# Kernel optimization log

Measured on AMD Instinct MI355X. Metric: run time of the kernel, lower is better.

Reference implementation:

```python
"""Hybrid streaming encoder trunk: one inference step for first-chunk and later-chunk requests.

Each of DEPTH layers: x += W_out [GLA group ; Diff-attention group](RMSNorm(x)), then x += SwiGLU(RMSNorm(x)); final RMSNorm.
One combined input projection per layer feeds both head groups (parallel, Hymba style).
Token mixers are chunk-causal (CHUNK = 64). GLA runs forward in time with per-frame causality.
Differential attention uses the block-causal chunk mask plus a shared T5 relative-position bias.

Inputs:
  x_prompt     (BATCH, SEQ, D_MODEL)        first SEQ frames of BATCH new streams, positions 0..SEQ-1
  x_sample     (DEC_BATCH, DEC_SEQ, D_MODEL) next frames of running streams, positions PAST_LEN..PAST_LEN+DEC_SEQ-1
  cache_diff_k (DEPTH, DEC_BATCH, PAST_LEN, DIFF_HEADS, 2*DIFF_HEAD_DIM)  keys [k1;k2] of the past frames
  cache_diff_v (DEPTH, DEC_BATCH, PAST_LEN, DIFF_HEADS, DIFF_DV)          values of the past frames
  state_gla    (DEPTH, DEC_BATCH, GLA_HEADS, GLA_DK, GLA_DV)              GLA recurrent matrix state
  + weights (see setup_inputs).
Output tuple:
  (y_prompt        (BATCH, SEQ, D_MODEL),
   y_sample        (DEC_BATCH, DEC_SEQ, D_MODEL),
   new_k_prompt    (DEPTH, BATCH, SEQ, DIFF_HEADS, 2*DIFF_HEAD_DIM),
   new_v_prompt    (DEPTH, BATCH, SEQ, DIFF_HEADS, DIFF_DV),
   new_gla_prompt  (DEPTH, BATCH, GLA_HEADS, GLA_DK, GLA_DV),
   new_k_sample    (DEPTH, DEC_BATCH, DEC_SEQ, DIFF_HEADS, 2*DIFF_HEAD_DIM),
   new_v_sample    (DEPTH, DEC_BATCH, DEC_SEQ, DIFF_HEADS, DIFF_DV),
   new_gla_sample  (DEPTH, DEC_BATCH, GLA_HEADS, GLA_DK, GLA_DV))
"""
import math
import jax, jax.numpy as jnp
from jax import lax

D_MODEL = 1024
BATCH = 1
SEQ = 16384
DEPTH = 4
DEC_BATCH = 16
DEC_SEQ = 64
PAST_LEN = 4096

CHUNK = 64
Q_BLOCK = 128
MIX_WIDTH = D_MODEL
GLA_WIDTH = MIX_WIDTH // 2
GLA_HEADS = 4
GLA_DV = GLA_WIDTH // GLA_HEADS
GLA_DK = GLA_DV // 2
GLA_GATE_RANK = 16
GLA_GATE_NORMALIZER = 16.0
DIFF_WIDTH = MIX_WIDTH - GLA_WIDTH
DIFF_HEADS = 4
DIFF_DV = DIFF_WIDTH // DIFF_HEADS
DIFF_HEAD_DIM = DIFF_DV // 2
DIFF_KDIM = 2 * DIFF_HEAD_DIM
T5_BUCKETS = 32
T5_MAX_DIST = 128
D_FF = ((8 * D_MODEL // 3 + 255) // 256) * 256
NEG_INF = -1e30
RMS_EPS = 1e-6
IN_SPLITS = (GLA_HEADS * GLA_DK, GLA_HEADS * GLA_DK, GLA_WIDTH, GLA_WIDTH, GLA_GATE_RANK,
             DIFF_HEADS * DIFF_KDIM, DIFF_HEADS * DIFF_KDIM, DIFF_WIDTH)
D_IN = 2 * GLA_HEADS * GLA_DK + 2 * GLA_WIDTH + GLA_GATE_RANK + 2 * DIFF_HEADS * DIFF_KDIM + DIFF_WIDTH


def split_points():
    pts, acc = [], 0
    for s in IN_SPLITS[:-1]:
        acc += s
        pts.append(acc)
    return pts


def rmsnorm(x, g):
    xf = x.astype(jnp.float32)
    y = xf * lax.rsqrt(jnp.mean(xf * xf, axis=-1, keepdims=True) + RMS_EPS)
    return (y * g.astype(jnp.float32)).astype(x.dtype)


def t5_bucket(rel):
    """Bidirectional T5 bucket of rel = key_pos - query_pos (int32) -> [0, T5_BUCKETS)."""
    nb = T5_BUCKETS // 2
    max_exact = nb // 2
    ret = jnp.where(rel > 0, nb, 0)
    n = jnp.abs(rel)
    nf = jnp.maximum(n, 1).astype(jnp.float32)
    large = max_exact + (jnp.log(nf / max_exact) / math.log(T5_MAX_DIST / max_exact)
                         * (nb - max_exact)).astype(jnp.int32)
    large = jnp.minimum(large, nb - 1)
    return ret + jnp.where(n < max_exact, n, large)


def gla_chunk(S, q, k, v, log_a):
    """One block of the per-frame causal GLA recurrence S_t = diag(a_t) S_{t-1} + k_t^T v_t, o_t = q_t S_t.
    S [B,H,DK,DV]; q,k,log_a [B,L,H,DK]; v [B,L,H,DV]. Returns (S_new, o [B,L,H,DV] float32)."""
    L = q.shape[1]
    b = jnp.cumsum(log_a.astype(jnp.float32), axis=1)
    causal = jnp.tril(jnp.ones((L, L), dtype=bool))
    rel = b[:, :, None] - b[:, None, :]
    decay = jnp.exp(jnp.where(causal[None, :, :, None, None], rel, NEG_INF))
    scores = jnp.einsum('bthd,bshd,btshd->bhts', q, k, decay)
    o_intra = jnp.einsum('bhts,bshv->bthv', scores, v)
    o_inter = jnp.einsum('bthd,bhdv->bthv', q * jnp.exp(b), S)
    b_last = b[:, -1]
    k_dec = k * jnp.exp(b_last[:, None] - b)
    S_new = jnp.exp(b_last)[..., None] * S + jnp.einsum('bshd,bshv->bhdv', k_dec, v)
    return S_new.astype(S.dtype), (o_intra + o_inter).astype(jnp.float32)


def gla_prompt(q, k, v, log_a):
    B, T = q.shape[:2]
    n = T // CHUNK

    def to_chunks(a):
        return jnp.moveaxis(a.reshape(B, n, CHUNK, *a.shape[2:]), 1, 0)

    S0 = jnp.zeros((B, GLA_HEADS, GLA_DK, GLA_DV), jnp.float32)
    S_fin, o = lax.scan(lambda S, c: gla_chunk(S, *c), S0,
                        (to_chunks(q), to_chunks(k), to_chunks(v), to_chunks(log_a)))
    o = jnp.moveaxis(o, 0, 1).reshape(B, T, GLA_HEADS, GLA_DV)
    return o, S_fin


def diff_attend(q, k, v, qpos, kpos, lam, rel_bias):
    """Differential attention. q [B,Q,H,2,d], k [B,K,H,2,d], v [B,K,H,DV] -> [B,Q,H,DV] float32."""
    logits = jnp.einsum('bqhmd,bkhmd->bhmqk', q, k).astype(jnp.float32) * (DIFF_HEAD_DIM ** -0.5)
    bias = jnp.transpose(rel_bias[t5_bucket(kpos[None, :] - qpos[:, None])].astype(jnp.float32), (2, 0, 1))
    allowed = (kpos[None, :] // CHUNK) <= (qpos[:, None] // CHUNK)
    logits = jnp.where(allowed, logits + bias[None, :, None], NEG_INF)
    p = jax.nn.softmax(logits, axis=-1)
    a = p[:, :, 0] - lam * p[:, :, 1]
    return jnp.einsum('bhqk,bkhv->bqhv', a, v.astype(jnp.float32))


def diff_prompt(q, k, v, lam, rel_bias):
    B, T = q.shape[:2]
    nb = T // Q_BLOCK
    qb = jnp.moveaxis(q.reshape(B, nb, Q_BLOCK, *q.shape[2:]), 1, 0)
    starts = jnp.arange(nb, dtype=jnp.int32) * Q_BLOCK
    kpos = jnp.arange(T, dtype=jnp.int32)

    def block(args):
        qblk, s = args
        return diff_attend(qblk, k, v, s + jnp.arange(Q_BLOCK, dtype=jnp.int32), kpos, lam, rel_bias)

    o = lax.map(block, (qb, starts))
    return jnp.moveaxis(o, 0, 1).reshape(B, T, DIFF_HEADS, DIFF_DV)


def run_trunk(x, past_k, past_v, gla_state, w_in, gla_w_alpha2, gla_b_alpha, gla_norm_g,
              diff_lambda, diff_norm_g, w_out, norm_mix_g, norm_ffn_g, w_ffn_in, w_ffn_out,
              final_norm_g, rel_bias):
    """past_k / past_v / gla_state are None for first-chunk requests."""
    B, T, _ = x.shape
    new_k, new_v, new_s = [], [], []
    for l in range(DEPTH):
        xn = rmsnorm(x, norm_mix_g[l])
        gq, gk, gv, gg, glr, dq, dk, dv = jnp.split(xn @ w_in[l], split_points(), axis=-1)
        q = gq.reshape(B, T, GLA_HEADS, GLA_DK) * (GLA_DK ** -0.5)
        k = gk.reshape(B, T, GLA_HEADS, GLA_DK)
        v = gv.reshape(B, T, GLA_HEADS, GLA_DV)
        z = (glr @ gla_w_alpha2[l] + gla_b_alpha[l]).astype(jnp.float32)
        log_a = (jax.nn.log_sigmoid(z) / GLA_GATE_NORMALIZER).reshape(B, T, GLA_HEADS, GLA_DK)
        if gla_state is None:
            o_gla, s_fin = gla_prompt(q, k, v, log_a)
        else:
            s_fin, o_gla = gla_chunk(gla_state[l], q, k, v, log_a)
        o_gla = rmsnorm(o_gla, gla_norm_g[l]).reshape(B, T, GLA_WIDTH) * jax.nn.silu(gg.astype(jnp.float32))
        lam_init = 0.8 - 0.6 * math.exp(-0.3 * l)
        lp = diff_lambda[l].astype(jnp.float32)
        lam = jnp.exp(jnp.sum(lp[0] * lp[1])) - jnp.exp(jnp.sum(lp[2] * lp[3])) + lam_init
        qd = dq.reshape(B, T, DIFF_HEADS, 2, DIFF_HEAD_DIM)
        kd = dk.reshape(B, T, DIFF_HEADS, 2, DIFF_HEAD_DIM)
        vd = dv.reshape(B, T, DIFF_HEADS, DIFF_DV)
        if past_k is None:
            o_diff = diff_prompt(qd, kd, vd, lam, rel_bias)
        else:
            P = past_k.shape[2]
            k_all = jnp.concatenate([past_k[l].reshape(B, P, DIFF_HEADS, 2, DIFF_HEAD_DIM), kd], axis=1)
            v_all = jnp.concatenate([past_v[l], vd], axis=1)
            qpos = P + jnp.arange(T, dtype=jnp.int32)
            kpos = jnp.arange(P + T, dtype=jnp.int32)
            o_diff = diff_attend(qd, k_all, v_all, qpos, kpos, lam, rel_bias)
        o_diff = rmsnorm(o_diff, diff_norm_g[l]).reshape(B, T, DIFF_WIDTH) * (1.0 - lam_init)
        x = x + jnp.concatenate([o_gla, o_diff], axis=-1).astype(x.dtype) @ w_out[l]
        hn = rmsnorm(x, norm_ffn_g[l])
        gate, up = jnp.split(hn @ w_ffn_in[l], 2, axis=-1)
        x = x + (jax.nn.silu(gate) * up) @ w_ffn_out[l]
        new_k.append(dk.reshape(B, T, DIFF_HEADS, DIFF_KDIM))
        new_v.append(vd)
        new_s.append(s_fin)
    y = rmsnorm(x, final_norm_g)
    return y, jnp.stack(new_k), jnp.stack(new_v), jnp.stack(new_s)


def setup_inputs(seed: int = 0) -> dict:
    key = jax.random.key(seed)
    ks = jax.random.split(key, 18)
    f32 = jnp.float32

    def nrm(k, shape, scale):
        return jax.random.normal(k, shape, f32) * scale

    return {
        'x_prompt': nrm(ks[0], (BATCH, SEQ, D_MODEL), 1.0),
        'x_sample': nrm(ks[1], (DEC_BATCH, DEC_SEQ, D_MODEL), 1.0),
        'cache_diff_k': nrm(ks[2], (DEPTH, DEC_BATCH, PAST_LEN, DIFF_HEADS, DIFF_KDIM), 1.0),
        'cache_diff_v': nrm(ks[3], (DEPTH, DEC_BATCH, PAST_LEN, DIFF_HEADS, DIFF_DV), 1.0),
        'state_gla': nrm(ks[4], (DEPTH, DEC_BATCH, GLA_HEADS, GLA_DK, GLA_DV), 0.5),
        'w_in': nrm(ks[5], (DEPTH, D_MODEL, D_IN), D_MODEL ** -0.5),
        'gla_w_alpha2': nrm(ks[6], (DEPTH, GLA_GATE_RANK, GLA_HEADS * GLA_DK), GLA_GATE_RANK ** -0.5),
        'gla_b_alpha': nrm(ks[7], (DEPTH, GLA_HEADS * GLA_DK), 0.1),
        'gla_norm_g': 1.0 + nrm(ks[8], (DEPTH, GLA_DV), 0.02),
        'diff_lambda': nrm(ks[9], (DEPTH, 4, DIFF_HEAD_DIM), 0.1),
        'diff_norm_g': 1.0 + nrm(ks[10], (DEPTH, DIFF_DV), 0.02),
        'w_out': nrm(ks[11], (DEPTH, MIX_WIDTH, D_MODEL), MIX_WIDTH ** -0.5),
        'norm_mix_g': 1.0 + nrm(ks[12], (DEPTH, D_MODEL), 0.02),
        'norm_ffn_g': 1.0 + nrm(ks[13], (DEPTH, D_MODEL), 0.02),
        'w_ffn_in': nrm(ks[14], (DEPTH, D_MODEL, 2 * D_FF), D_MODEL ** -0.5),
        'w_ffn_out': nrm(ks[15], (DEPTH, D_FF, D_MODEL), D_FF ** -0.5),
        'final_norm_g': 1.0 + nrm(ks[16], (D_MODEL,), 0.02),
        'rel_bias': nrm(ks[17], (T5_BUCKETS, DIFF_HEADS), 0.5),
    }


def reference(x_prompt, x_sample, cache_diff_k, cache_diff_v, state_gla, w_in, gla_w_alpha2,
              gla_b_alpha, gla_norm_g, diff_lambda, diff_norm_g, w_out, norm_mix_g, norm_ffn_g,
              w_ffn_in, w_ffn_out, final_norm_g, rel_bias):
    y_prompt, new_k_prompt, new_v_prompt, new_gla_prompt = run_trunk(
        x_prompt, None, None, None, w_in, gla_w_alpha2, gla_b_alpha, gla_norm_g, diff_lambda,
        diff_norm_g, w_out, norm_mix_g, norm_ffn_g, w_ffn_in, w_ffn_out, final_norm_g, rel_bias)
    y_sample, new_k_sample, new_v_sample, new_gla_sample = run_trunk(
        x_sample, cache_diff_k, cache_diff_v, state_gla, w_in, gla_w_alpha2, gla_b_alpha, gla_norm_g,
        diff_lambda, diff_norm_g, w_out, norm_mix_g, norm_ffn_g, w_ffn_in, w_ffn_out, final_norm_g, rel_bias)
    return (y_prompt, y_sample, new_k_prompt, new_v_prompt, new_gla_prompt,
            new_k_sample, new_v_sample, new_gla_sample)
```

## Files before the change

### kernel.hip

```cpp
#include <hip/hip_runtime.h>
#include <cstdio>
#include <cstdint>
namespace pg8 {
#define PG8_LAS __attribute__((address_space(3)))
typedef unsigned short bf16_t;
typedef short bf16x8 __attribute__((ext_vector_type(8)));
typedef float f32x4 __attribute__((ext_vector_type(4)));
typedef unsigned u32x4 __attribute__((ext_vector_type(4)));
constexpr int BM = 256, BK = 64, HALF = 128, HTB = HALF * BK * 2  , STAGE_BYTES = 8 * HTB, NXCD = 8, WGM = 8;

__host__ __device__ __forceinline__ int lds_byte(int r, int c) { const int st = (r >> 4) * 2 + (c >> 5), rr = r & 15, cc = c & 31, ob = rr * 64 + cc * 2; return st * 1024 + (ob ^ (((ob >> 9) & 1) << 5)); }
__host__ __device__ __forceinline__ void stage_rc(int b, int& R, int& C) { const int st = b / 1024, sb = b % 1024, swz = sb ^ (((sb >> 9) & 1) << 5); R = (st >> 1) * 16 + swz / 64; C = (st & 1) * 32 + (swz % 64) / 2; }
__host__ __device__ __forceinline__ int perm32(int rho) { const int n = rho >> 4, i = rho & 15; return 8 * (i >> 2) + 4 * n + (i & 3); }

struct Unit { int pm, pn; };
struct Gemm { const bf16_t* A; const bf16_t* Bt; int M, N, K; };

struct StaticOrder {
    int nM, nN, nwg, G, c;
    __host__ __device__ void init(int M, int N, int G_, int c_) { nM = M / BM; nN = N / BM; nwg = nM * nN; G = G_; c = c_; }
    __host__ __device__ bool next(int i, Unit& u) const {
        const long L = (long)i * G + c; if (L >= nwg) return false;
        int wgid = (int)L; { const int q = nwg / NXCD, r = nwg % NXCD, xcd = wgid % NXCD, off = wgid / NXCD; wgid = (xcd < r ? xcd * (q + 1) : r * (q + 1) + (xcd - r) * q) + off; }
        const int nig = WGM * nN, gid = wgid / nig, fm = gid * WGM, gsz = (nM - fm) < WGM ? (nM - fm) : WGM;
        u.pm = fm + ((wgid % nig) % gsz); u.pn = (wgid % nig) / gsz; return true;
    }
    __device__ __forceinline__ void a_ready(const Unit&) const {}
    __device__ __forceinline__ void done(const Unit&) const {}
};

__device__ __forceinline__ unsigned cvt_pk_bf16(float lo, float hi) { unsigned r; asm volatile("v_cvt_pk_bf16_f32 %0, %1, %2" : "=v"(r) : "v"(lo), "v"(hi)); return r; }
__device__ __forceinline__ float silu_f(float v) { return v * __builtin_amdgcn_rcpf(1.f + __expf(-v)); }
__device__ __forceinline__ float logsig_f(float z) { return fminf(z, 0.f) - log1pf(__expf(-fabsf(z))); }

__device__ __forceinline__ float row_rstd(const float* rsq, int row) {
    const f32x4* p = (const f32x4*)(rsq + (size_t)row * 16); const f32x4 a = p[0], b = p[1], c = p[2], d = p[3];
    const float s = ((a[0] + a[1]) + (a[2] + a[3])) + ((b[0] + b[1]) + (b[2] + b[3])) + (((c[0] + c[1]) + (c[2] + c[3])) + ((d[0] + d[1]) + (d[2] + d[3])));
    return 1.f / sqrtf(s * (1.f / 1024.f) + 1e-6f);
}
constexpr int IN_N = 3328;
constexpr int PROMPT_ROWS = 16384;

struct EpiIn {
    static constexpr bool PERM = true, AFTER_DRAIN = false;
    unsigned char* ws; float* out; int layer;
    size_t act_off, loga_off;
    const PG8_LAS float* rstd;
    __device__ __forceinline__ void operator()(const f32x4 (&acc)[2][2][4][2], const Unit& u, int wr, int wc, int fr, int fq, int ui) const {
        const int row0 = u.pm * BM + wr * 64 + fr; const int pn = u.pn; const int cl0 = wc * 32 + 8 * fq;
        float* fo = nullptr; int fld = 512;
        if (pn == 2) { fo = (float*)(ws + loga_off) + (size_t)row0 * 256 + cl0; fld = 256; }
        else if (pn >= 9) { const bool samp = (u.pm >= PROMPT_ROWS / BM); const bool isv = (pn >= 11);
            const size_t b = samp ? (isv ? (size_t)87162880 : (size_t)85065728) + (size_t)layer * 524288 : (isv ? (size_t)51380224 : (size_t)17825792) + (size_t)layer * 8388608;
            fo = out + b + (size_t)(row0 - (samp ? PROMPT_ROWS : 0)) * 512 + ((pn - 9) & 1) * 256 + cl0; }
        bf16_t* ab = (bf16_t*)(ws + act_off) + (size_t)row0 * IN_N + pn * BM + cl0;
        const float qsc = (pn == 7 || pn == 8) ? 0.18033688011112042f : 1.f;
#pragma unroll
        for (int ai = 0; ai < 2; ++ai)
#pragma unroll
            for (int m = 0; m < 4; ++m) { const size_t ro = (size_t)(ai * HALF + m * 16);
                const float rs = rstd[ui * BM + wr * 64 + fr + ai * HALF + m * 16] * qsc;
#pragma unroll
                for (int bj = 0; bj < 2; ++bj) { f32x4 v0 = acc[ai][bj][m][0] * rs, v1 = acc[ai][bj][m][1] * rs;
                    u32x4 w; w.x = cvt_pk_bf16(v0[0], v0[1]); w.y = cvt_pk_bf16(v0[2], v0[3]); w.z = cvt_pk_bf16(v1[0], v1[1]); w.w = cvt_pk_bf16(v1[2], v1[3]);
                    *(u32x4*)(ab + ro * IN_N + bj * HALF) = w;
                    if (fo) { *(f32x4*)(fo + ro * fld + bj * HALF) = v0; *(f32x4*)(fo + ro * fld + bj * HALF + 4) = v1; } } }
    }
};

struct EpiSwi {
    static constexpr bool PERM = true, AFTER_DRAIN = false;
    bf16_t* H; int ldh; const PG8_LAS float* rstd;
    __device__ __forceinline__ void operator()(const f32x4 (&acc)[2][2][4][2], const Unit& u, int wr, int wc, int fr, int fq, int ui) const {
        const int row0 = u.pm * BM + wr * 64 + fr; bf16_t* hb = H + (size_t)row0 * ldh + u.pn * HALF + wc * 32 + 8 * fq;
#pragma unroll
        for (int ai = 0; ai < 2; ++ai)
#pragma unroll
            for (int m = 0; m < 4; ++m) { const float rs = rstd[ui * BM + wr * 64 + fr + ai * HALF + m * 16];
                const f32x4 g0 = acc[ai][0][m][0] * rs, g1 = acc[ai][0][m][1] * rs, u0 = acc[ai][1][m][0] * rs, u1 = acc[ai][1][m][1] * rs;
                u32x4 w; w.x = cvt_pk_bf16(silu_f(g0[0]) * u0[0], silu_f(g0[1]) * u0[1]); w.y = cvt_pk_bf16(silu_f(g0[2]) * u0[2], silu_f(g0[3]) * u0[3]);
                w.z = cvt_pk_bf16(silu_f(g1[0]) * u1[0], silu_f(g1[1]) * u1[1]); w.w = cvt_pk_bf16(silu_f(g1[2]) * u1[2], silu_f(g1[3]) * u1[3]);
                *(u32x4*)(hb + (size_t)(ai * HALF + m * 16) * ldh) = w; }
    }
};

struct EpiRes {
    static constexpr bool PERM = true, AFTER_DRAIN = false;
    const float* srcp; const float* srcs; float* dst; bf16_t* xb; float* rowsq;
    __device__ __forceinline__ void operator()(const f32x4 (&acc)[2][2][4][2], const Unit& u, int wr, int wc, int fr, int fq, int ui) const {
        const int row0 = u.pm * BM + wr * 64 + fr; const int c0 = u.pn * BM + wc * 32 + 8 * fq;
        const bool samp = (u.pm >= PROMPT_ROWS / BM);
        const float* sb = (samp ? srcs + (size_t)(row0 - PROMPT_ROWS) * 1024 : srcp + (size_t)row0 * 1024) + c0;
        float* db = dst + (size_t)row0 * 1024 + c0; bf16_t* xbb = xb + (size_t)row0 * 1024 + c0;
#pragma unroll
        for (int ai = 0; ai < 2; ++ai)
#pragma unroll
            for (int m = 0; m < 4; ++m) { const size_t ro = (size_t)(ai * HALF + m * 16) * 1024; float sq = 0.f;
#pragma unroll
                for (int bj = 0; bj < 2; ++bj) { const f32x4 s0 = *(const f32x4*)(sb + ro + bj * HALF), s1 = *(const f32x4*)(sb + ro + bj * HALF + 4);
                    const f32x4 v0 = s0 + acc[ai][bj][m][0], v1 = s1 + acc[ai][bj][m][1];
                    *(f32x4*)(db + ro + bj * HALF) = v0; *(f32x4*)(db + ro + bj * HALF + 4) = v1;
                    sq += (v0[0] * v0[0] + v0[1] * v0[1]) + (v0[2] * v0[2] + v0[3] * v0[3]) + (v1[0] * v1[0] + v1[1] * v1[1]) + (v1[2] * v1[2] + v1[3] * v1[3]);
                    u32x4 w; w.x = cvt_pk_bf16(v0[0], v0[1]); w.y = cvt_pk_bf16(v0[2], v0[3]); w.z = cvt_pk_bf16(v1[0], v1[1]); w.w = cvt_pk_bf16(v1[2], v1[3]);
                    *(u32x4*)(xbb + ro + bj * HALF) = w; }
                sq += __shfl_xor(sq, 16); sq += __shfl_xor(sq, 32);
                if (fq == 0) rowsq[(size_t)(row0 + ai * HALF + m * 16) * 16 + u.pn * 4 + wc] = sq;
                if (m & 1) asm volatile("" ::: "memory"); }
    }
};
template <class Epi, class Sched, bool ALIGN_EPI = false, bool SP2 = false>
__device__ __forceinline__ void gemm_phase(PG8_LAS unsigned char* lds, const Gemm g, const Sched& S, const Epi& E) {
    int tid_ = threadIdx.x; asm volatile("" : "+v"(tid_));
    const int tid = tid_, wid = __builtin_amdgcn_readfirstlane(tid >> 6), lane = tid & 63, wr = wid >> 2, wc = wid & 3, fr = lane & 15, fq = lane >> 4;
    const int K = g.K, nt = K / BK;
    unsigned voffA[2], voffB[2];
#pragma unroll
    for (int i = 0; i < 2; ++i) { int R, C; stage_rc(tid * 16 + i * 8192, R, C); const int Rb = Epi::PERM ? ((R & ~31) + perm32(R & 31)) : R;
        voffA[i] = (unsigned)(R * K + C) * 2u; voffB[i] = (unsigned)(Rb * K + C) * 2u; }
    const size_t kstep = (size_t)(BK * 2);
    const size_t hstep = (size_t)HALF * K * 2;
    const size_t tstep = 2 * hstep;
    const unsigned ldsw = (unsigned)wid * 1024u;
    const int aoff = lds_byte(wr * 64 + fr, fq * 8), boff = lds_byte(wc * 32 + fr, fq * 8);
#define PG8_SA(b, h) (((b) * 2 + (h)) * HTB)
#define PG8_SB(b, h) ((4 + (b) * 2 + (h)) * HTB)
#define PG8_STAGE(bufoff, gbase, voff) do { _Pragma("unroll") for (int _i = 0; _i < 2; ++_i) \
        __builtin_amdgcn_global_load_lds((const unsigned*)((const char*)(gbase) + (voff)[_i]), (PG8_LAS unsigned*)(lds + (bufoff) + ldsw + _i * 8192), 16, 0, 0); } while (0)
#define PG8_LDA(dst, b, h) do { _Pragma("unroll") for (int m = 0; m < 4; ++m) _Pragma("unroll") for (int k = 0; k < 2; ++k) dst[m][k] = *(const PG8_LAS bf16x8*)(lds + PG8_SA(b, h) + aoff + m * 2048 + k * 1024); } while (0)
#define PG8_LDB(dst, b, h) do { _Pragma("unroll") for (int n = 0; n < 2; ++n) _Pragma("unroll") for (int k = 0; k < 2; ++k) dst[n][k] = *(const PG8_LAS bf16x8*)(lds + PG8_SB(b, h) + boff + n * 2048 + k * 1024); } while (0)
#define PG8_MMA(ai, bj, At, Bt) do { __builtin_amdgcn_s_setprio(1); _Pragma("unroll") for (int m = 0; m < 4; ++m) _Pragma("unroll") for (int n = 0; n < 2; ++n) _Pragma("unroll") for (int k = 0; k < 2; ++k) \
        acc[ai][bj][m][n] = __builtin_amdgcn_mfma_f32_16x16x32_bf16(Bt[n][k], At[m][k], acc[ai][bj][m][n], 0, 0, 0); __builtin_amdgcn_s_setprio(0); } while (0)
#define PG8_WAIT_V(n) asm volatile("s_waitcnt vmcnt(" #n ")" ::: "memory")
#define PG8_WAIT_L(n) asm volatile("s_waitcnt lgkmcnt(" #n ")" ::: "memory")
#define PG8_BAR __builtin_amdgcn_s_barrier()
#define PG8_SCHED __builtin_amdgcn_sched_barrier(0)
    Unit cur, nxt; int ui = 0;
    if (!S.next(0, cur)) return;
    f32x4 acc[2][2][4][2];
#pragma unroll
    for (int a = 0; a < 2; ++a)
#pragma unroll
        for (int b = 0; b < 2; ++b)
#pragma unroll
            for (int m = 0; m < 4; ++m)
#pragma unroll
                for (int n = 0; n < 2; ++n) acc[a][b][m][n] = (f32x4){0.f, 0.f, 0.f, 0.f};
    bf16x8 At[4][2], B0[2][2], B1[2][2];
    const char* cA = (const char*)g.A + (size_t)cur.pm * tstep; const char* cB = (const char*)g.Bt + (size_t)cur.pn * tstep;
    S.a_ready(cur);
    if constexpr (SP2) {
        PG8_STAGE(PG8_SB(0, 0), cB, voffB); PG8_STAGE(PG8_SB(0, 1), cB + hstep, voffB); PG8_STAGE(PG8_SA(0, 0), cA, voffA); PG8_STAGE(PG8_SA(0, 1), cA + hstep, voffA);
        if (wr == 1) PG8_BAR;
        PG8_WAIT_V(2); PG8_BAR;
        PG8_STAGE(PG8_SB(1, 0), cB + kstep, voffB); PG8_STAGE(PG8_SA(1, 0), cA + kstep, voffA); PG8_STAGE(PG8_SB(1, 1), cB + hstep + kstep, voffB);
        PG8_WAIT_V(6); PG8_BAR;
    } else {
        PG8_STAGE(PG8_SB(0, 0), cB, voffB); PG8_STAGE(PG8_SA(0, 0), cA, voffA); PG8_STAGE(PG8_SB(0, 1), cB + hstep, voffB); PG8_STAGE(PG8_SA(0, 1), cA + hstep, voffA);
        if (wr == 1) PG8_BAR;
        PG8_WAIT_V(4); PG8_BAR;
        PG8_STAGE(PG8_SB(1, 0), cB + kstep, voffB); PG8_STAGE(PG8_SA(1, 0), cA + kstep, voffA); PG8_STAGE(PG8_SB(1, 1), cB + hstep + kstep, voffB);
        PG8_WAIT_V(6); PG8_BAR;
    }
    for (;;) {
        const bool has_next = S.next(ui + 1, nxt);
        const char* nA = has_next ? (const char*)g.A + (size_t)nxt.pm * tstep : cA; const char* nB = has_next ? (const char*)g.Bt + (size_t)nxt.pn * tstep : cB;
        for (int t = 0; t < nt; t += 2) {
            const bool last = (t == nt - 2);
            const char* a1 = cA + (size_t)(t + 1) * kstep;
            const char* a2 = last ? nA : cA + (size_t)(t + 2) * kstep; const char* b2 = last ? nB : cB + (size_t)(t + 2) * kstep;
            const char* a3 = a2 + kstep; const char* b3 = b2 + kstep;
            if (last && has_next) S.a_ready(nxt);
            if constexpr (SP2) {
            PG8_LDB(B0, 0, 0); PG8_LDB(B1, 0, 1); PG8_SCHED; PG8_LDA(At, 0, 0); PG8_STAGE(PG8_SA(1, 1), a1 + hstep, voffA);
            PG8_WAIT_V(8); PG8_WAIT_L(0); PG8_BAR; PG8_MMA(0, 0, At, B0); PG8_MMA(0, 1, At, B1); PG8_BAR; PG8_SCHED;
            PG8_LDA(At, 0, 1); PG8_STAGE(PG8_SB(0, 0), b2, voffB); PG8_STAGE(PG8_SB(0, 1), b2 + hstep, voffB); PG8_STAGE(PG8_SA(0, 0), a2, voffA);
            PG8_WAIT_V(8); PG8_WAIT_L(0); PG8_BAR; PG8_MMA(1, 0, At, B0); PG8_MMA(1, 1, At, B1); PG8_BAR; PG8_SCHED;
            PG8_LDB(B0, 1, 0); PG8_LDB(B1, 1, 1); PG8_SCHED; PG8_LDA(At, 1, 0); PG8_STAGE(PG8_SA(0, 1), a2 + hstep, voffA);
            PG8_WAIT_V(8); PG8_WAIT_L(0); PG8_BAR; PG8_MMA(0, 0, At, B0); PG8_MMA(0, 1, At, B1); PG8_BAR; PG8_SCHED;
            PG8_LDA(At, 1, 1); PG8_STAGE(PG8_SB(1, 0), b3, voffB); PG8_STAGE(PG8_SB(1, 1), b3 + hstep, voffB); PG8_STAGE(PG8_SA(1, 0), a3, voffA);
            PG8_WAIT_V(8); PG8_WAIT_L(0); PG8_BAR; PG8_MMA(1, 0, At, B0); PG8_MMA(1, 1, At, B1); PG8_BAR; PG8_SCHED;
            } else {
            PG8_LDB(B0, 0, 0); PG8_SCHED; PG8_LDA(At, 0, 0); PG8_STAGE(PG8_SA(1, 1), a1 + hstep, voffA);
            PG8_WAIT_L(8); PG8_BAR; PG8_WAIT_L(0); PG8_MMA(0, 0, At, B0); PG8_BAR; PG8_SCHED;
            PG8_LDB(B1, 0, 1); PG8_STAGE(PG8_SB(0, 0), b2, voffB);
            PG8_BAR; PG8_WAIT_L(0); PG8_MMA(0, 1, At, B1); PG8_BAR;
            PG8_LDA(At, 0, 1); PG8_STAGE(PG8_SA(0, 0), a2, voffA);
            PG8_BAR; PG8_WAIT_L(0); PG8_MMA(1, 0, At, B0); PG8_BAR; PG8_SCHED;
            PG8_STAGE(PG8_SB(0, 1), b2 + hstep, voffB);
            PG8_WAIT_V(6); PG8_BAR; PG8_MMA(1, 1, At, B1); PG8_BAR;
            PG8_LDB(B0, 1, 0); PG8_SCHED; PG8_LDA(At, 1, 0); PG8_STAGE(PG8_SA(0, 1), a2 + hstep, voffA);
            PG8_WAIT_L(8); PG8_BAR; PG8_WAIT_L(0); PG8_MMA(0, 0, At, B0); PG8_BAR; PG8_SCHED;
            PG8_LDB(B1, 1, 1); PG8_STAGE(PG8_SB(1, 0), b3, voffB);
            PG8_BAR; PG8_WAIT_L(0); PG8_MMA(0, 1, At, B1); PG8_BAR;
            PG8_LDA(At, 1, 1); PG8_STAGE(PG8_SA(1, 0), a3, voffA);
            PG8_BAR; PG8_WAIT_L(0); PG8_MMA(1, 0, At, B0); PG8_BAR; PG8_SCHED;
            PG8_STAGE(PG8_SB(1, 1), b3 + hstep, voffB);
            PG8_WAIT_V(6); PG8_BAR; PG8_MMA(1, 1, At, B1); PG8_BAR;
            }
        }
        if constexpr (ALIGN_EPI) { if (wr == 0) PG8_BAR; }
        if constexpr (!Epi::AFTER_DRAIN) { E(acc, cur, wr, wc, fr, fq, ui); S.done(cur); }
        if (!has_next) break;
#pragma unroll
        for (int a = 0; a < 2; ++a)
#pragma unroll
            for (int b = 0; b < 2; ++b)
#pragma unroll
                for (int m = 0; m < 4; ++m)
#pragma unroll
                    for (int n = 0; n < 2; ++n) acc[a][b][m][n] = (f32x4){0.f, 0.f, 0.f, 0.f};
        cur = nxt; cA = nA; cB = nB; ++ui;
        if constexpr (ALIGN_EPI) { if (wr == 1) PG8_BAR; }
    }
    PG8_WAIT_V(0);
    if constexpr (!ALIGN_EPI) { if (wr == 0) PG8_BAR; }
    PG8_BAR;
    if constexpr (Epi::AFTER_DRAIN) { E.fused(acc, cur, wr, wc, fr, fq, lds, wid, lane); S.done(cur); }
#undef PG8_SA
#undef PG8_SB
#undef PG8_STAGE
#undef PG8_LDA
#undef PG8_LDB
#undef PG8_MMA
#undef PG8_WAIT_V
#undef PG8_WAIT_L
#undef PG8_BAR
#undef PG8_SCHED
}
}
constexpr int NWAVES = 8;
constexpr int DM = 1024, SEQ = 16384, DEPTH = 4, DECB = 16, DECS = 64, PAST = 4096;
constexpr int M = SEQ + DECB * DECS;
constexpr int NIN = pg8::IN_N;
constexpr int DFF = 2816, NF1 = 2 * DFF;
constexpr int WIN_ORIG = 3088;
constexpr int NCHUNK = M / 64;
constexpr int NPCH = SEQ / 64;
constexpr float RMS_EPS = 1e-6f;
constexpr size_t OY = 0, OK_P = 17825792, OV_P = 51380224, OG_P = 84934656, OK_S = 85065728, OV_S = 87162880, OG_S = 89260032, OUT_TOTAL = 91357184;

constexpr size_t MiB = 1u << 20;
constexpr size_t WS_CTL = 0, CTL_ZERO_BYTES = 1 * MiB;
constexpr size_t WS_W = 2 * MiB, W_LAYER = 25 * MiB;
constexpr size_t WO_IN = 0, WO_OUT = 6815744, WO_F1 = WO_OUT + 2 * MiB, WO_F2 = WO_F1 + 11 * MiB;
static_assert(WO_F2 + (size_t)DM * DFF * 2 == W_LAYER, "weight map");
constexpr size_t WS_X = 104 * MiB;
constexpr size_t WS_XN = 172 * MiB;
constexpr size_t WS_ACT = 206 * MiB;
constexpr size_t WS_MIX = 317 * MiB;
constexpr size_t WS_H = 351 * MiB;
constexpr size_t WS_LOGA = 445 * MiB;
constexpr size_t WS_U = 462 * MiB;
constexpr size_t WS_D = 496 * MiB;
constexpr size_t WS_SC = 497 * MiB;
constexpr size_t WS_OI = 529 * MiB;
constexpr size_t WS_QT = 563 * MiB;
constexpr size_t WS_RSQ = 576 * MiB;
constexpr size_t WS_END = 588 * MiB;
static_assert(WS_X + (size_t)M * DM * 4 <= WS_XN && WS_XN + (size_t)M * DM * 2 <= WS_ACT && WS_ACT + (size_t)M * NIN * 2 <= WS_MIX && WS_MIX + (size_t)M * DM * 2 <= WS_H &&
              WS_H + (size_t)M * DFF * 2 <= WS_LOGA && WS_LOGA + (size_t)M * 256 * 4 <= WS_U && WS_U + (size_t)NCHUNK * 4 * 64 * 128 * 4 <= WS_D && WS_D + (size_t)NCHUNK * 4 * 64 * 4 <= WS_SC &&
              WS_SC + (size_t)NPCH * 4 * 64 * 128 * 4 <= WS_OI && WS_OI + (size_t)M * 512 * 4 <= WS_QT && WS_QT + (size_t)M * 256 * 2 <= WS_RSQ && WS_RSQ + (size_t)9 * M * 64 <= WS_END, "d_ws map");
constexpr int CW_TMO = 0, CW_CODE = 1;
constexpr int CW_BAR = 4096;
constexpr int CW_QUEUE = 16384;

constexpr int RING_OFF = 0, RING_BYTES = 131072;
constexpr int LDSCTL_OFF = RING_BYTES, MISC_OFF = LDSCTL_OFF + 320;
constexpr int LDS_BYTES = 147456;

#define GAS __attribute__((address_space(1)))
#define LAS __attribute__((address_space(3)))
typedef unsigned short bf16;
typedef unsigned v4u __attribute__((ext_vector_type(4)));
typedef unsigned v2u __attribute__((ext_vector_type(2)));
typedef float f32x4 __attribute__((ext_vector_type(4)));
typedef float f32x16 __attribute__((ext_vector_type(16)));
typedef short bf16x8 __attribute__((ext_vector_type(8)));
typedef short s16x4 __attribute__((ext_vector_type(4)));
typedef GAS unsigned gu32;
#define RLX_AGENT __ATOMIC_RELAXED, __HIP_MEMORY_SCOPE_AGENT
#define LDS_WAIT() asm volatile("s_waitcnt lgkmcnt(0)" ::: "memory")
#define VM_WAIT() asm volatile("s_waitcnt vmcnt(0)" ::: "memory")
__device__ __forceinline__ unsigned f2bf(float f) { unsigned u = __builtin_bit_cast(unsigned, f); return (u + 0x7fffu + ((u >> 16) & 1u)) >> 16; }
__device__ __forceinline__ unsigned pk2(float lo, float hi) { return f2bf(lo) | (f2bf(hi) << 16); }
__device__ __forceinline__ float bf2f(unsigned short b) { return __builtin_bit_cast(float, (unsigned)b << 16); }
__device__ __forceinline__ float wave_sum(float v) {
#pragma unroll
    for (int o = 1; o < 64; o <<= 1) v += __shfl_xor(v, o);
    return v;
}
#define XB_TMO      128
#define XB_XCNT(j)  (256  + 64 * (j))
#define XB_XSUB(j)  (1280 + 64 * (j))
#define XB_XGEN(j)  (2304 + 64 * (j))
#define XB_TOP      3328
#define XB_TOPGEN   3392
#define XCD_BAR_WORDS 3456
#define XB_SPIN_CAP (1u << 18)

__device__ __forceinline__ unsigned xb_ld(unsigned* p)              { return __hip_atomic_load(p, __ATOMIC_RELAXED, __HIP_MEMORY_SCOPE_AGENT); }
__device__ __forceinline__ unsigned xb_add(unsigned* p, unsigned v) { return __hip_atomic_fetch_add(p, v, __ATOMIC_RELAXED, __HIP_MEMORY_SCOPE_AGENT); }
__device__ __forceinline__ unsigned xb_xcc_id() { return (unsigned)__builtin_amdgcn_s_getreg((3 << 11) | 20) & 0xFu; }
#define XB_SPIN(cond, bar) do { unsigned _sp = 0; while (cond) { __builtin_amdgcn_s_sleep(1); \
    if ((++_sp & 255u) == 0u) { if (xb_ld(&(bar)[XB_TMO])) break; if (_sp > XB_SPIN_CAP) { atomicAdd(&(bar)[XB_TMO], 1u); break; } } } } while (0)

struct XcdBarrier {
    unsigned* bar; unsigned x;
    volatile LAS unsigned* st;
};

__device__ __forceinline__ XcdBarrier xcd_barrier_post(unsigned* bar, volatile LAS unsigned* st) {
    XcdBarrier b; b.bar = bar; b.x = xb_xcc_id(); b.st = st;
    if (threadIdx.x == 0) (void)xb_add(&bar[XB_XCNT(b.x)], 1u);
    return b;
}
__device__ __forceinline__ void xcd_barrier_complete(unsigned* bar, unsigned x, unsigned& nloc, unsigned& nx) {
    const unsigned G = gridDim.x * gridDim.y * gridDim.z;
    unsigned sum, cnt, mine, sp = 0u;
    for (;;) {
        sum = 0u; cnt = 0u; mine = 0u;
#pragma unroll
        for (unsigned j = 0; j < 16; ++j) { const unsigned c = xb_ld(&bar[XB_XCNT(j)]); sum += c; cnt += (c > 0u) ? 1u : 0u; mine = (j == x) ? c : mine; }
        if (sum == G) break;
        __builtin_amdgcn_s_sleep(1);
        if ((++sp & 255u) == 0u) { if (xb_ld(&bar[XB_TMO])) break; if (sp > XB_SPIN_CAP) { atomicAdd(&bar[XB_TMO], 1u); break; } }
    }
    nloc = mine > 0u ? mine : 1u; nx = cnt > 0u ? cnt : 1u;
}

__device__ __forceinline__ void xcd_barrier(const XcdBarrier& b) {
    asm volatile("s_waitcnt vmcnt(0)" ::: "memory");
    __syncthreads();
    if (threadIdx.x == 0) {
        unsigned* bar = b.bar;
        __builtin_amdgcn_s_waitcnt(0);
        unsigned nloc = b.st[0], nx = b.st[1];
        if (nloc == 0u) { xcd_barrier_complete(bar, b.x, nloc, nx); b.st[0] = nloc; b.st[1] = nx; }
        const unsigned old = xb_add(&bar[XB_XSUB(b.x)], 1u);
        const unsigned gen = old / nloc;
        if (old + 1u == (gen + 1u) * nloc) {
            __builtin_amdgcn_fence(__ATOMIC_RELEASE, "agent");
            asm volatile("s_waitcnt vmcnt(0)" ::: "memory");
            const unsigned og = xb_add(&bar[XB_TOP], 1u);
            const unsigned tg = og / nx;
            if (og + 1u == (tg + 1u) * nx) xb_add(&bar[XB_TOPGEN], 1u);
            else XB_SPIN(xb_ld(&bar[XB_TOPGEN]) == tg, bar);
            __builtin_amdgcn_fence(__ATOMIC_ACQUIRE, "agent");
            xb_add(&bar[XB_XGEN(b.x)], 1u);
            asm volatile("s_waitcnt vmcnt(0)" ::: "memory");
        } else {
            XB_SPIN(xb_ld(&bar[XB_XGEN(b.x)]) == gen, bar);
            __builtin_amdgcn_fence(__ATOMIC_ACQUIRE, "agent");
            asm volatile("s_waitcnt vmcnt(0)" ::: "memory");
        }
    }
    __syncthreads();
}
struct Frame {
    LAS unsigned char* lds;
};
__device__ __forceinline__ int grid_n() { return (int)gridDim.x; }
__device__ __forceinline__ int vcu_id() { const int G = (int)gridDim.x, bx = (int)blockIdx.x; return (G % 8 == 0) ? (bx % 8) * (G / 8) + bx / 8 : bx; }
__device__ __forceinline__ int fresh_tid() { int t = threadIdx.x; asm volatile("" : "+v"(t)); return t; }

__device__ __forceinline__ void tr_store(LAS float* scr, bf16* WT, int K, int dstrow0, int k0, int lane) {
    LDS_WAIT(); asm volatile("" ::: "memory");
    const int c = lane & 7;
#pragma unroll
    for (int j = 0; j < 4; ++j) { const int n = (lane >> 3) + 8 * j; const LAS float* s = scr + (8 * c) * 33 + n;
        v4u o; o.x = pk2(s[0 * 33], s[1 * 33]); o.y = pk2(s[2 * 33], s[3 * 33]); o.z = pk2(s[4 * 33], s[5 * 33]); o.w = pk2(s[6 * 33], s[7 * 33]);
        *(GAS v4u*)(WT + (size_t)(dstrow0 + n) * K + k0 + 8 * c) = o; }
    LDS_WAIT(); asm volatile("" ::: "memory");
}
__device__ __forceinline__ void tr_item(const float* W, int ld, int K, int srccol0, bf16* WT, int dstrow0, int k0, LAS float* scr, int lane, const float* gk) {
    const int ks = lane >> 3, nq = (lane & 7) * 4; f32x4 v[8];
#pragma unroll
    for (int i = 0; i < 8; ++i) v[i] = *(const f32x4*)(W + (size_t)(k0 + 8 * i + ks) * ld + srccol0 + nq);
#pragma unroll
    for (int i = 0; i < 8; ++i) { const int kk = 8 * i + ks; f32x4 x = v[i]; if (gk) x = x * gk[k0 + kk];
        LAS float* d = scr + kk * 33 + nq; d[0] = x[0]; d[1] = x[1]; d[2] = x[2]; d[3] = x[3]; }
    tr_store(scr, WT, K, dstrow0, k0, lane);
}
__device__ __forceinline__ void tr_item_z(const float* Win, const float* a2, int n0z, bf16* WT, int k0, LAS float* scr, int lane, const float* gk) {
    float av[16];
#pragma unroll
    for (int r = 0; r < 16; ++r) av[r] = a2[r * 256 + n0z + (lane & 31)];
#pragma unroll 8
    for (int i = 0; i < 32; ++i) { const int kk = 2 * i + (lane >> 5); const float* wr_ = Win + (size_t)(k0 + kk) * WIN_ORIG + 1536; float s = 0.f;
#pragma unroll
        for (int r = 0; r < 16; ++r) s = fmaf(wr_[r], av[r], s);
        scr[kk * 33 + (lane & 31)] = s * gk[k0 + kk]; }
    tr_store(scr, WT, DM, 512 + n0z, k0, lane);
}

struct Args { const float* in[18]; float* out; unsigned char* ws; };
constexpr int PTAB_OFF = MISC_OFF + 128;
__device__ __forceinline__ const float* inp(const Frame& F, int i) {
    unsigned off = (unsigned)(PTAB_OFF + 8 * i); asm volatile("" : "+v"(off));
    const volatile LAS unsigned* t = (const volatile LAS unsigned*)(F.lds + off);
    const unsigned lo = __builtin_amdgcn_readfirstlane(t[0]), hi = __builtin_amdgcn_readfirstlane(t[1]);
    return (const float*)(((unsigned long long)hi << 32) | lo);
}
__device__ __forceinline__ float* outp(const Frame& F) { return (float*)inp(F, 18); }
__device__ __forceinline__ unsigned char* wsp(const Frame& F) { return (unsigned char*)inp(F, 19); }

__device__ __forceinline__ void p0_prologue(Frame& F) {
    const int tid_ = fresh_tid(), lane_ = tid_ & 63, wave_ = __builtin_amdgcn_readfirstlane(tid_ >> 6);
    LAS float* scr = (LAS float*)(F.lds + RING_OFF + wave_ * 16384);
    const int gw = vcu_id() * NWAVES + wave_, NGW = grid_n() * NWAVES;
    constexpr int I_IN = 16 * 104, I_OUT = 16 * 32, I_F1 = 16 * 176, I_F2 = 44 * 32, I_L = I_IN + I_OUT + I_F1 + I_F2;
    for (int it = gw; it < DEPTH * I_L; it += NGW) {
        const int l = it / I_L; int r = it % I_L;
        unsigned char* wl = wsp(F) + WS_W + (size_t)l * W_LAYER;
        if (r < I_IN) { const int kb = r / 104, nb = r % 104, n0 = 32 * nb; const float* W = inp(F, 5) + (size_t)l * DM * WIN_ORIG;
            if (n0 >= 512 && n0 < 768) tr_item_z(W, inp(F, 6) + (size_t)l * 16 * 256, n0 - 512, (bf16*)(wl + WO_IN), 64 * kb, scr, lane_, inp(F, 12) + (size_t)l * DM);
            else { const int src = n0 < 512 ? n0 : (n0 < 1792 ? n0 - 256 : n0 - 240); tr_item(W, WIN_ORIG, DM, src, (bf16*)(wl + WO_IN), n0, 64 * kb, scr, lane_, inp(F, 12) + (size_t)l * DM); }
            continue; }
        r -= I_IN;
        if (r < I_OUT) { const int kb = r / 32, nb = r % 32; tr_item(inp(F, 11) + (size_t)l * DM * DM, DM, DM, 32 * nb, (bf16*)(wl + WO_OUT), 32 * nb, 64 * kb, scr, lane_, nullptr); continue; }
        r -= I_OUT;
        if (r < I_F1) { const int kb = r / 176, nb = r % 176, n0 = 32 * nb, pn = n0 >> 8, j = n0 & 255; const int src = j < 128 ? 128 * pn + j : DFF + 128 * pn + (j - 128);
            tr_item(inp(F, 14) + (size_t)l * DM * NF1, NF1, DM, src, (bf16*)(wl + WO_F1), n0, 64 * kb, scr, lane_, inp(F, 13) + (size_t)l * DM); continue; }
        r -= I_F1;
        { const int kb = r / 32, nb = r % 32; tr_item(inp(F, 15) + (size_t)l * DFF * DM, DM, DFF, 32 * nb, (bf16*)(wl + WO_F2), 32 * nb, 64 * kb, scr, lane_, nullptr); }
    }
}

__device__ __forceinline__ void rows_to_bf16_sq(Frame& F, const float* srcp, const float* srcs, bf16* XB, float* rowsq) {
    const int tid_ = fresh_tid(), lane_ = tid_ & 63, wave_ = __builtin_amdgcn_readfirstlane(tid_ >> 6);
    const int gw = vcu_id() * NWAVES + wave_, NGW = grid_n() * NWAVES;
    for (int m = gw; m < M; m += NGW) {
        const float* xrow = m < SEQ ? srcp + (size_t)m * DM : srcs + (size_t)(m - SEQ) * DM;
        const GAS f32x4* xr = (const GAS f32x4*)xrow + lane_;
        f32x4 v[4]; float s = 0.f;
#pragma unroll
        for (int j = 0; j < 4; ++j) { v[j] = xr[64 * j]; s += (v[j].x * v[j].x + v[j].y * v[j].y) + (v[j].z * v[j].z + v[j].w * v[j].w); }
        s = wave_sum(s);
        GAS unsigned long long* o8 = (GAS unsigned long long*)(XB + (size_t)m * DM) + lane_;
#pragma unroll
        for (int j = 0; j < 4; ++j) o8[64 * j] = (unsigned long long)pk2(v[j].x, v[j].y) | ((unsigned long long)pk2(v[j].z, v[j].w) << 32);
        if (lane_ < 16) rowsq[(size_t)m * 16 + lane_] = lane_ == 0 ? s : 0.f;
    }
}
__device__ __forceinline__ void norm_rows_f32(Frame& F, const float* src, const float* g, float* out) {
    const int tid_ = fresh_tid(), lane_ = tid_ & 63, wave_ = __builtin_amdgcn_readfirstlane(tid_ >> 6);
    const int gw = vcu_id() * NWAVES + wave_, NGW = grid_n() * NWAVES;
    f32x4 gv[4];
#pragma unroll
    for (int j = 0; j < 4; ++j) gv[j] = ((const GAS f32x4*)g)[lane_ + 64 * j];
    for (int m = gw; m < M; m += NGW) {
        const GAS f32x4* xr = (const GAS f32x4*)(src + (size_t)m * DM) + lane_;
        f32x4 v[4]; float s = 0.f;
#pragma unroll
        for (int j = 0; j < 4; ++j) { v[j] = xr[64 * j]; s += (v[j].x * v[j].x + v[j].y * v[j].y) + (v[j].z * v[j].z + v[j].w * v[j].w); }
        const float rstd = 1.f / sqrtf(wave_sum(s) * (1.f / DM) + RMS_EPS);
        GAS f32x4* o = (GAS f32x4*)(out + (size_t)m * DM) + lane_;
#pragma unroll
        for (int j = 0; j < 4; ++j) o[64 * j] = v[j] * rstd * gv[j];
    }
}

constexpr int RSTD_OFF = MISC_OFF + 512;
static_assert(RSTD_OFF + 8 * 256 * 4 <= LDS_BYTES, "rstd table");
__device__ __forceinline__ void rstd_prepass(Frame& F, const pg8::StaticOrder& S, const float* rsq) {
    const int tid_ = fresh_tid(); LAS float* tab = (LAS float*)(F.lds + RSTD_OFF);
    for (int idx = tid_; idx < 8 * 256; idx += NWAVES * 64) { pg8::Unit u; if (!S.next(idx >> 8, u)) break; tab[idx] = pg8::row_rstd(rsq, u.pm * 256 + (idx & 255)); }
    __syncthreads();
}

namespace att {
typedef float f32x8 __attribute__((ext_vector_type(8)));
typedef unsigned u32x4 __attribute__((ext_vector_type(4)));
constexpr float THRL = 8.f * 1.4426950408889634f;
constexpr int SHM_V = 16384, SHM_K = 16384;
constexpr int OFF_V = 0, OFF_K = 2 * SHM_V;
constexpr int RK = 0, RV = 3 * SHM_K;
constexpr int OFF_WS = 6 * SHM_K, OFF_TAB = OFF_WS + 2048, TAB_N = 384, OFF_LAM = OFF_TAB + 4 * TAB_N * 4, OFF_G3 = OFF_LAM + 256, OFF_QL = OFF_G3 + 1024, OFF_END = OFF_QL + 4 * 4096;
static_assert(OFF_END <= RING_BYTES, "attention LDS map");
#define KSWZ(row, colB) ((row) * 256 + ((colB) ^ (((row) & 7) << 4)))
#define SBAR() __builtin_amdgcn_sched_barrier(0)
__device__ __forceinline__ int crow(int r, int hi) { return (r & 3) + 8 * (r >> 2) + 4 * hi; }
__device__ __forceinline__ unsigned cvtpk(float lo, float hi) { unsigned r; asm volatile("v_cvt_pk_bf16_f32 %0, %1, %2" : "=v"(r) : "v"(lo), "v"(hi)); return r; }
template <bool F32> struct Stage;
template <> struct Stage<false> { using E = bf16; using T = bf16x8;
  __device__ static __forceinline__ T ld8(const E* p) { return *reinterpret_cast<const bf16x8*>(p); }
  __device__ static __forceinline__ bf16x8 tobf(T x) { return x; } };
template <> struct Stage<true> { using E = float; using T = f32x8;
  __device__ static __forceinline__ T ld8(const E* p) { return *reinterpret_cast<const f32x8*>(p); }
  __device__ static __forceinline__ bf16x8 tobf(T x) { u32x4 w = {cvtpk(x[0], x[1]), cvtpk(x[2], x[3]), cvtpk(x[4], x[5]), cvtpk(x[6], x[7])}; return __builtin_bit_cast(bf16x8, w); } };

__device__ __forceinline__ float rowmax32(const f32x16& p0, const f32x16& p1) {
  float pmax = p0[0];
#pragma unroll
  for (int r = 1; r < 16; ++r) pmax = fmaxf(pmax, p0[r]);
#pragma unroll
  for (int r = 0; r < 16; ++r) pmax = fmaxf(pmax, p1[r]);
  auto rr = __builtin_amdgcn_permlane32_swap(__float_as_uint(pmax), __float_as_uint(pmax), false, false);
  return fmaxf(__uint_as_float(rr[0]), __uint_as_float(rr[1]));
}
__device__ __forceinline__ void partialSM(f32x16& p0, f32x16& p1, float& m_reg, float& mn, float& alpha) {
  const float pmax = rowmax32(p0, p1);
  if (__builtin_expect(__all(pmax - m_reg <= THRL), 1)) { mn = m_reg; alpha = 1.f; }
  else { mn = fmaxf(m_reg, pmax); alpha = __builtin_amdgcn_exp2f(m_reg - mn); m_reg = mn; }
#pragma unroll
  for (int r = 0; r < 16; ++r) p0[r] -= mn;
#pragma unroll
  for (int r = 0; r < 16; ++r) p1[r] -= mn;
#pragma unroll
  for (int r = 0; r < 16; ++r) p0[r] = __builtin_amdgcn_exp2f(p0[r]);
}
__device__ __forceinline__ void finishSM(f32x16& p0, f32x16& p1, float alpha, float& l_reg, bf16x8& pa0, bf16x8& pa1, bf16x8& pa2, bf16x8& pa3) {
#pragma unroll
  for (int r = 0; r < 16; ++r) p1[r] = __builtin_amdgcn_exp2f(p1[r]);
  float ps = 0;
#pragma unroll
  for (int r = 0; r < 16; ++r) ps += p0[r];
#pragma unroll
  for (int r = 0; r < 16; ++r) ps += p1[r];
  { auto rr = __builtin_amdgcn_permlane32_swap(__float_as_uint(ps), __float_as_uint(ps), false, false);
    ps = __uint_as_float(rr[0]) + __uint_as_float(rr[1]); }
  l_reg = l_reg * alpha + ps;
#define PK4(P, BASE, OUT) do { unsigned a0 = cvtpk(P[BASE + 0], P[BASE + 1]), a1 = cvtpk(P[BASE + 2], P[BASE + 3]);   \
    unsigned b0 = cvtpk(P[BASE + 4], P[BASE + 5]), b1 = cvtpk(P[BASE + 6], P[BASE + 7]);                              \
    auto r0 = __builtin_amdgcn_permlane32_swap(a0, b0, false, false); auto r1 = __builtin_amdgcn_permlane32_swap(a1, b1, false, false); \
    u32x4 w = {r0[0], r1[0], r0[1], r1[1]}; OUT = __builtin_bit_cast(bf16x8, w); } while (0)
  PK4(p0, 0, pa0); PK4(p0, 8, pa1); PK4(p1, 0, pa2); PK4(p1, 8, pa3);
#undef PK4
}
template <bool QL>
__device__ __forceinline__ void qkt(f32x16& p0, f32x16& p1, const LAS char* Ks, const bf16x8* qr, const LAS char* ql, int r32, int hi, int g) {
  p0 = f32x16{}; p1 = f32x16{};
#pragma unroll
  for (int d0 = 0; d0 < 4; ++d0) { const int cb = ((g * 4 + d0) * 16 + hi * 8) * 2;
    const bf16x8 b0 = *(const LAS bf16x8*)(Ks + KSWZ(r32, cb));
    const bf16x8 b1 = *(const LAS bf16x8*)(Ks + KSWZ(32 + r32, cb));
    bf16x8 q; if constexpr (QL) q = *(const LAS bf16x8*)(ql + d0 * 1024); else q = qr[d0];
    p0 = __builtin_amdgcn_mfma_f32_32x32x16_bf16(b0, q, p0, 0, 0, 0);
    p1 = __builtin_amdgcn_mfma_f32_32x32x16_bf16(b1, q, p1, 0, 0, 0); }
}
__device__ __forceinline__ int v_st(int k, int c) { const int kk = (k & ~0xC) | ((k & 4) << 1) | ((k & 8) >> 1); return ((kk >> 3) * 4 + (c >> 5)) * 512 + ((kk & 7) * 32 + (c & 31)) * 2; }
__device__ __forceinline__ int v_rd_base(int lane) { return ((lane & 3) << 3) | (((lane >> 2) & 3) << 6) | (((lane >> 4) & 1) << 5) | (((lane >> 5) & 1) << 8); }
constexpr int v_rd_off(int d0, int ks, int half) { return d0 * 512 + ks * 4096 + half * 2048; }
typedef short v4i16_t __attribute__((ext_vector_type(4)));
template <int OFF> __device__ __forceinline__ s16x4 tr_read(const LAS char* vb) {
  return __builtin_bit_cast(s16x4, __builtin_amdgcn_ds_read_tr16_b64_v4i16((LAS v4i16_t*)(vb + OFF)));
}
template <int D0> __device__ __forceinline__ void pv_one(f32x16& od, const LAS char* vb, bf16x8 pa0, bf16x8 pa1, bf16x8 pa2, bf16x8 pa3) {
  const s16x4 l0 = tr_read<v_rd_off(D0, 0, 0)>(vb), h0 = tr_read<v_rd_off(D0, 0, 1)>(vb), l1 = tr_read<v_rd_off(D0, 1, 0)>(vb), h1 = tr_read<v_rd_off(D0, 1, 1)>(vb);
  const s16x4 l2 = tr_read<v_rd_off(D0, 2, 0)>(vb), h2 = tr_read<v_rd_off(D0, 2, 1)>(vb), l3 = tr_read<v_rd_off(D0, 3, 0)>(vb), h3 = tr_read<v_rd_off(D0, 3, 1)>(vb);
#define PK(L, H) (bf16x8){L[0], L[1], L[2], L[3], H[0], H[1], H[2], H[3]}
  od = __builtin_amdgcn_mfma_f32_32x32x16_bf16(pa0, PK(l0, h0), od, 0, 0, 0);
  od = __builtin_amdgcn_mfma_f32_32x32x16_bf16(pa1, PK(l1, h1), od, 0, 0, 0);
  od = __builtin_amdgcn_mfma_f32_32x32x16_bf16(pa2, PK(l2, h2), od, 0, 0, 0);
  od = __builtin_amdgcn_mfma_f32_32x32x16_bf16(pa3, PK(l3, h3), od, 0, 0, 0);
#undef PK
}
__device__ __forceinline__ void pv_d0(f32x16* o, const LAS char* vb, bf16x8 pa0, bf16x8 pa1, bf16x8 pa2, bf16x8 pa3) {
  pv_one<0>(o[0], vb, pa0, pa1, pa2, pa3); pv_one<1>(o[1], vb, pa0, pa1, pa2, pa3); pv_one<2>(o[2], vb, pa0, pa1, pa2, pa3); pv_one<3>(o[3], vb, pa0, pa1, pa2, pa3);
}

__device__ __forceinline__ int t5_bucket(int rel) {
  const int ret = rel > 0 ? 16 : 0; const int n = rel < 0 ? -rel : rel;
  if (n < 8) return ret + n;
  int large = 8 + (31 - __builtin_clz((unsigned)(n * n))) - 6; if (large > 15) large = 15;
  return ret + large;
}
__device__ __forceinline__ void attn_setup(LAS unsigned char* lds, const float* rel_bias, const float* lamp  , int layer) {
  const int tid = fresh_tid();
  LAS float* tab = (LAS float*)(lds + OFF_TAB);
  for (int e = tid; e < 4 * TAB_N; e += 512) { const int h = e / TAB_N, idx = e % TAB_N, rel = idx - 255;
    tab[e] = (rel_bias[t5_bucket(rel) * 4 + h] - rel_bias[15 * 4 + h]) * 1.4426950408889634f; }
  if (tid < 64) { const float a = lamp[tid] * lamp[64 + tid], b = lamp[128 + tid] * lamp[192 + tid];
    const float sa = wave_sum(a), sb = wave_sum(b);
    if (tid == 0) { const float lam_init = 0.8f - 0.6f * expf(-0.3f * (float)layer);
      ((LAS float*)(lds + OFF_LAM))[0] = expf(sa) - expf(sb) + lam_init; ((LAS float*)(lds + OFF_LAM))[1] = 1.f - lam_init; } }
  __syncthreads();
}


__device__ __forceinline__ void glds16(const void* gsrc, unsigned lds_dst) { unsigned keep;
  asm volatile("s_mov_b32 %0, m0\n\ts_mov_b32 m0, %2\n\ts_nop 0\n\tglobal_load_lds_dwordx4 %1, off\n\ts_mov_b32 m0, %0" : "=&s"(keep) : "v"(gsrc), "s"(lds_dst) : "memory"); }
__device__ __forceinline__ void attn_unit_prompt(LAS unsigned char* lds, const bf16* Kg, const bf16* Vg, const bf16* Qrow0, bf16* Orow0, int NT, int qpos0, int h, const float* gnorm) {
  constexpr int LDK = 3328;
  const int tid = fresh_tid(), wid = __builtin_amdgcn_readfirstlane(tid >> 6), lane = tid & 63, r32 = lane & 31, hi = lane >> 5;
  const int g = wid >> 2, rb = wid & 3;
  LAS char* K_lds = (LAS char*)lds + RK; LAS char* V_lds = (LAS char*)lds + RV;
  LAS float* wsf = (LAS float*)(lds + OFF_WS) + wid * 64; LAS float* li_l = wsf; LAS float* al_l = wsf + 32;
  const LAS float* tab = (const LAS float*)(lds + OFF_TAB) + h * TAB_N;
  float mhat = 0.f, l_reg = 0.f; f32x16 o[4] = {}; bf16x8 qr[4];
  f32x16 negm = {};
  const bf16* Qw = Qrow0 + (size_t)(rb * 32 + r32) * 3328 + g * 64 + hi * 8;
#pragma unroll
  for (int d0 = 0; d0 < 4; ++d0) qr[d0] = *reinterpret_cast<const bf16x8*>(Qw + d0 * 16);
  const int qpos = qpos0 + rb * 32 + r32;
  unsigned kso0, vso0;
  { const int row = 8 * wid + (lane >> 4); kso0 = (unsigned)(row * LDK * 2 + (((lane & 15) ^ (row & 7)) << 4));
    const int kk = wid * 8 + ((lane & 31) >> 2), k = (kk & ~0xC) | ((kk & 4) << 1) | ((kk & 8) >> 1), c = (lane >> 5) * 32 + (lane & 3) * 8; vso0 = (unsigned)((k * LDK + c) * 2); }
#define KSO(p_) ((p_) == 0 ? kso0 : kso0 + (unsigned)(4 * LDK * 2) + ((kso0 & 64u) ? (unsigned)-64 : 64u))
#define VSO(p_) (vso0 + (unsigned)((p_) * 128))
  const int pw = wid * 2048; const unsigned kl0 = (unsigned)(uintptr_t)K_lds, vl0 = (unsigned)(uintptr_t)V_lds;
#define DMA_K(t, so) do { const char* kb_ = (const char*)(Kg + (size_t)(t) * 64 * LDK); _Pragma("unroll") for (int p_ = 0; p_ < 2; ++p_) \
    glds16(kb_ + KSO(p_), (unsigned)__builtin_amdgcn_readfirstlane((int)(kl0 + (unsigned)((so) + pw + p_ * 1024)))); } while (0)
#define DMA_V(t, so) do { const char* vb_ = (const char*)(Vg + (size_t)(t) * 64 * LDK); _Pragma("unroll") for (int p_ = 0; p_ < 2; ++p_) \
    glds16(vb_ + VSO(p_), (unsigned)__builtin_amdgcn_readfirstlane((int)(vl0 + (unsigned)((so) + pw + p_ * 1024)))); } while (0)
#define WAITBAR(j) do { if ((j) + 2 < NT) asm volatile("s_waitcnt vmcnt(4)\n\ts_barrier" ::: "memory"); else asm volatile("s_waitcnt vmcnt(0)\n\ts_barrier" ::: "memory"); } while (0)
#define RESC(a) do { if (__any((a) < 1.f)) { if (hi == 0) al_l[r32] = (a); asm volatile("s_waitcnt lgkmcnt(0)" ::: "memory"); \
    _Pragma("unroll") for (int d = 0; d < 4; ++d) _Pragma("unroll") for (int r = 0; r < 16; ++r) o[d][r] *= al_l[crow(r, hi)]; } } while (0)
#define QKT(P0, P1, Ks) do { const LAS char* ks_ = (Ks); _Pragma("unroll") for (int d0 = 0; d0 < 4; ++d0) { const int cb = ((g * 4 + d0) * 16 + hi * 8) * 2; \
      const bf16x8 b0 = *(const LAS bf16x8*)(ks_ + KSWZ(r32, cb)); const bf16x8 b1 = *(const LAS bf16x8*)(ks_ + KSWZ(32 + r32, cb)); \
      if (d0 == 0) { P0 = __builtin_amdgcn_mfma_f32_32x32x16_bf16(b0, qr[0], negm, 0, 0, 0); P1 = __builtin_amdgcn_mfma_f32_32x32x16_bf16(b1, qr[0], negm, 0, 0, 0); } \
      else { P0 = __builtin_amdgcn_mfma_f32_32x32x16_bf16(b0, qr[d0], P0, 0, 0, 0); P1 = __builtin_amdgcn_mfma_f32_32x32x16_bf16(b1, qr[d0], P1, 0, 0, 0); } } } while (0)
#define PARTIAL(P0, P1, AL, FIRST) do { const float rm_ = rowmax32(P0, P1); AL = 1.f; \
    if ((FIRST) || __any(rm_ > THRL)) { const float dl_ = (FIRST) ? rm_ : fmaxf(rm_, 0.f); mhat += dl_; \
      _Pragma("unroll") for (int r = 0; r < 16; ++r) { P0[r] -= dl_; P1[r] -= dl_; } \
      _Pragma("unroll") for (int r = 0; r < 16; ++r) negm[r] = -mhat; \
      if (!(FIRST)) { AL = __builtin_amdgcn_exp2f(-dl_); l_reg *= AL; } } \
    _Pragma("unroll") for (int r = 0; r < 16; ++r) P0[r] = __builtin_amdgcn_exp2f(P0[r]); } while (0)
#define FINISH(P0, P1) do { _Pragma("unroll") for (int r = 0; r < 16; ++r) P1[r] = __builtin_amdgcn_exp2f(P1[r]); \
    { float ps_ = 0.f; _Pragma("unroll") for (int r = 0; r < 16; ++r) ps_ += P0[r]; _Pragma("unroll") for (int r = 0; r < 16; ++r) ps_ += P1[r]; \
      auto rr_ = __builtin_amdgcn_permlane32_swap(__float_as_uint(ps_), __float_as_uint(ps_), false, false); l_reg += __uint_as_float(rr_[0]) + __uint_as_float(rr_[1]); } \
    PK4_(P0, 0, pa0); PK4_(P0, 8, pa1); PK4_(P1, 0, pa2); PK4_(P1, 8, pa3); } while (0)
#define PK4_(P, BASE, OUT) do { unsigned a0 = cvtpk(P[BASE + 0], P[BASE + 1]), a1 = cvtpk(P[BASE + 2], P[BASE + 3]);   \
    unsigned b0 = cvtpk(P[BASE + 4], P[BASE + 5]), b1 = cvtpk(P[BASE + 6], P[BASE + 7]);                              \
    auto r0 = __builtin_amdgcn_permlane32_swap(a0, b0, false, false); auto r1 = __builtin_amdgcn_permlane32_swap(a1, b1, false, false); \
    u32x4 w = {r0[0], r1[0], r0[1], r1[1]}; OUT = __builtin_bit_cast(bf16x8, w); } while (0)
#define PV(vp) do { const LAS char* vp_ = (vp); pv_d0(o, vp_, pa0, pa1, pa2, pa3); } while (0)
#define BIASMASK(P0, P1, j) do { if ((j) >= NT - 4) { const bool msk_ = ((j) == NT - 1 && rb < 2); \
    if (msk_) { _Pragma("unroll") for (int r = 0; r < 16; ++r) { P0[r] = -1e30f; P1[r] = -1e30f; } } \
    else { const int base_ = 64 * (j) - qpos + 255 + 4 * hi; \
      _Pragma("unroll") for (int r = 0; r < 16; ++r) { const int i0_ = base_ + (r & 3) + 8 * (r >> 2); P0[r] += tab[i0_]; P1[r] += tab[i0_ + 32]; } } } } while (0)
#define ROT() do { const int t_ = s0; s0 = s1; s1 = s2; s2 = t_; } while (0)
  const LAS char* vrd = V_lds + v_rd_base(lane);
  f32x16 pA0, pA1, pB0, pB1; float alA = 1.f, alB = 1.f; bf16x8 pa0, pa1, pa2, pa3;
  int s0 = 2 * SHM_K, s1 = 0, s2 = SHM_K;
  asm volatile("s_waitcnt vmcnt(0)" ::: "memory");
  DMA_K(0, 0); DMA_K(1, SHM_K); DMA_V(0, 0);
  WAITBAR(0); DMA_K(2, s0); DMA_V(1, s2);
  QKT(pA0, pA1, K_lds + s1); BIASMASK(pA0, pA1, 0); PARTIAL(pA0, pA1, alA, true);
  ROT();
  for (int j = 1; j + 1 < NT; j += 2) {
    WAITBAR(j); if (j + 2 < NT) DMA_K(j + 2, s0); DMA_V(j + 1, s2);
    QKT(pB0, pB1, K_lds + s1); FINISH(pA0, pA1);
    PV(vrd + s0); BIASMASK(pB0, pB1, j); PARTIAL(pB0, pB1, alB, false); RESC(alB);
    ROT();
    WAITBAR(j + 1); if (j + 3 < NT) DMA_K(j + 3, s0); if (j + 2 < NT) DMA_V(j + 2, s2);
    QKT(pA0, pA1, K_lds + s1); FINISH(pB0, pB1);
    PV(vrd + s0); BIASMASK(pA0, pA1, j + 1); PARTIAL(pA0, pA1, alA, false); RESC(alA);
    ROT();
  }
  WAITBAR(NT - 1);
  QKT(pB0, pB1, K_lds + s1); FINISH(pA0, pA1);
  PV(vrd + s0); BIASMASK(pB0, pB1, NT - 1); PARTIAL(pB0, pB1, alB, false); RESC(alB);
  FINISH(pB0, pB1);
  PV(vrd + s1);
#undef DMA_K
#undef DMA_V
#undef KSO
#undef VSO
#undef WAITBAR
#undef RESC
#undef BIASMASK
#undef ROT
#undef QKT
#undef PARTIAL
#undef FINISH
#undef PK4_
#undef PV
  if (hi == 0) li_l[r32] = l_reg;
  asm volatile("s_waitcnt lgkmcnt(0)" ::: "memory");
  float rli[16];
#pragma unroll
  for (int r = 0; r < 16; ++r) rli[r] = __builtin_amdgcn_rcpf(li_l[crow(r, hi)]);
  __syncthreads();
  LAS float* X = (LAS float*)lds + rb * 4096 + lane;
  if (g == 1) {
#pragma unroll
    for (int r = 0; r < 16; ++r)
#pragma unroll
      for (int d0 = 0; d0 < 4; ++d0) X[(r * 4 + d0) * 64] = o[d0][r] * rli[r];
  }
  __syncthreads();
  if (g == 0) {
    const float lam = ((const LAS float*)(lds + OFF_LAM))[0], osc = ((const LAS float*)(lds + OFF_LAM))[1];
    float ss[16];
#pragma unroll
    for (int r = 0; r < 16; ++r) { float s = 0.f;
#pragma unroll
      for (int d0 = 0; d0 < 4; ++d0) { const float od = o[d0][r] * rli[r] - lam * X[(r * 4 + d0) * 64]; o[d0][r] = od; s += od * od; }
      ss[r] = s; }
#pragma unroll
    for (int r = 0; r < 16; ++r) { float s = ss[r]; s += __shfl_xor(s, 1); s += __shfl_xor(s, 2); s += __shfl_xor(s, 4); s += __shfl_xor(s, 8); s += __shfl_xor(s, 16);
      ss[r] = osc / sqrtf(s * (1.f / 128.f) + RMS_EPS); }
    float gn[4];
#pragma unroll
    for (int d0 = 0; d0 < 4; ++d0) gn[d0] = gnorm[d0 * 32 + r32];
    bf16* Ow = Orow0 + (size_t)(rb * 32) * 1024 + r32;
#pragma unroll
    for (int r = 0; r < 16; ++r) { const int orow = crow(r, hi);
#pragma unroll
      for (int d0 = 0; d0 < 4; ++d0) Ow[(size_t)orow * 1024 + d0 * 32] = (bf16)f2bf(o[d0][r] * ss[r] * gn[d0]); }
  }
  __syncthreads();
}

__device__ __forceinline__ void attn_unit_sample(LAS unsigned char* lds, const float* Kg, const float* Vg, const float* Kl, const float* Vl, const bf16* Qrow0, bf16* Orow0,
                                                 int qpos0, int h, const float* gnorm) {
  using St = Stage<true>; constexpr int LDK = 512, NT = 65;
  const int tid = fresh_tid(), wid = __builtin_amdgcn_readfirstlane(tid >> 6), lane = tid & 63, r32 = lane & 31, hi = lane >> 5;
  const int g = wid & 1, rb = (wid >> 1) & 1; const bool live = wid < 4;
  LAS char* V_lds = (LAS char*)lds + OFF_V; LAS char* K_lds = (LAS char*)lds + OFF_K;
  LAS float* wsf = (LAS float*)(lds + OFF_WS) + wid * 64; LAS float* li_l = wsf; LAS float* al_l = wsf + 32;
  const LAS float* tab = (const LAS float*)(lds + OFF_TAB) + h * TAB_N;
  float l_reg = 0; f32x16 o[4] = {};
#define BARRIER1() asm volatile("s_waitcnt lgkmcnt(0)\n\ts_barrier" ::: "memory")
  if (!live) {
    const int lt = tid - 256, sr = lt >> 4, sc = (lt & 15) * 8;
    typename St::T A[8], B[8];
#define LLOAD(X, t) do { const float* kb_ = (t) < 64 ? Kg + (size_t)(t) * 64 * LDK : Kl; const float* vb_ = (t) < 64 ? Vg + (size_t)(t) * 64 * LDK : Vl; \
      _Pragma("unroll") for (int i_ = 0; i_ < 4; ++i_) { X[i_] = St::ld8(vb_ + (size_t)(sr + 16 * i_) * LDK + sc); X[4 + i_] = St::ld8(kb_ + (size_t)(sr + 16 * i_) * LDK + sc); } } while (0)
#define LWRITE(X, b) do { _Pragma("unroll") for (int i_ = 0; i_ < 4; ++i_) { *(LAS bf16x8*)(V_lds + (b) * SHM_V + v_st(sr + 16 * i_, sc)) = St::tobf(X[i_]); \
      *(LAS bf16x8*)(K_lds + (b) * SHM_K + KSWZ(sr + 16 * i_, sc * 2)) = St::tobf(X[4 + i_]); } } while (0)
    LLOAD(A, 0); LLOAD(B, 1);
    asm volatile("s_waitcnt vmcnt(16)" ::: "memory"); LWRITE(A, 0); BARRIER1();
    for (int t = 0; t < NT; t += 2) {
      if (t + 2 < NT) LLOAD(A, t + 2);
      if (t + 1 < NT) { if (t + 2 < NT) asm volatile("s_waitcnt vmcnt(16)" ::: "memory"); else asm volatile("s_waitcnt vmcnt(0)" ::: "memory"); LWRITE(B, 1); }
      BARRIER1();
      if (t + 1 >= NT) break;
      if (t + 3 < NT) LLOAD(B, t + 3);
      if (t + 2 < NT) { if (t + 3 < NT) asm volatile("s_waitcnt vmcnt(16)" ::: "memory"); else asm volatile("s_waitcnt vmcnt(0)" ::: "memory"); LWRITE(A, 0); }
      BARRIER1();
    }
#undef LLOAD
#undef LWRITE
  } else {
    float m_reg = -1e30f; bf16x8 qr[4];
    const bf16* Qw = Qrow0 + (size_t)(rb * 32 + r32) * 3328 + g * 64 + hi * 8;
#pragma unroll
    for (int d0 = 0; d0 < 4; ++d0) qr[d0] = *reinterpret_cast<const bf16x8*>(Qw + d0 * 16);
    const int qpos = qpos0 + rb * 32 + r32;
    const LAS char* vb0 = V_lds + v_rd_base(lane);
    BARRIER1();
    for (int j = 0; j < NT; ++j) { const int bsel = j & 1;
      f32x16 p0, p1; float mn, al; bf16x8 pa0, pa1, pa2, pa3;
      qkt<false>(p0, p1, K_lds + bsel * SHM_K, qr, nullptr, r32, hi, g);
      if (j >= NT - 3) { const int base_ = 64 * j - qpos + 255 + 4 * hi;
#pragma unroll
        for (int r = 0; r < 16; ++r) { const int i0_ = base_ + (r & 3) + 8 * (r >> 2); p0[r] += tab[i0_]; p1[r] += tab[i0_ + 32]; } }
      partialSM(p0, p1, m_reg, mn, al);
      if (__any(al < 1.f)) { if (hi == 0) al_l[r32] = al; asm volatile("s_waitcnt lgkmcnt(0)" ::: "memory");
#pragma unroll
        for (int d = 0; d < 4; ++d)
#pragma unroll
          for (int r = 0; r < 16; ++r) o[d][r] *= al_l[crow(r, hi)]; }
      finishSM(p0, p1, al, l_reg, pa0, pa1, pa2, pa3);
      pv_d0(o, vb0 + bsel * SHM_V, pa0, pa1, pa2, pa3);
      BARRIER1(); }
  }
#undef BARRIER1
  __syncthreads();
  if (hi == 0) li_l[r32] = l_reg;
  asm volatile("s_waitcnt lgkmcnt(0)" ::: "memory");
  float rli[16];
#pragma unroll
  for (int r = 0; r < 16; ++r) rli[r] = __builtin_amdgcn_rcpf(li_l[crow(r, hi)]);
  LAS float* X = (LAS float*)lds + rb * 4096 + lane;
  if (live && g == 1) {
#pragma unroll
    for (int r = 0; r < 16; ++r)
#pragma unroll
      for (int d0 = 0; d0 < 4; ++d0) X[(r * 4 + d0) * 64] = o[d0][r] * rli[r];
  }
  __syncthreads();
  if (live && g == 0) {
    const float lam = ((const LAS float*)(lds + OFF_LAM))[0], osc = ((const LAS float*)(lds + OFF_LAM))[1];
    float ss[16];
#pragma unroll
    for (int r = 0; r < 16; ++r) { float s = 0.f;
#pragma unroll
      for (int d0 = 0; d0 < 4; ++d0) { const float od = o[d0][r] * rli[r] - lam * X[(r * 4 + d0) * 64]; o[d0][r] = od; s += od * od; }
      ss[r] = s; }
#pragma unroll
    for (int r = 0; r < 16; ++r) { float s = ss[r]; s += __shfl_xor(s, 1); s += __shfl_xor(s, 2); s += __shfl_xor(s, 4); s += __shfl_xor(s, 8); s += __shfl_xor(s, 16);
      ss[r] = osc / sqrtf(s * (1.f / 128.f) + RMS_EPS); }
    float gn[4];
#pragma unroll
    for (int d0 = 0; d0 < 4; ++d0) gn[d0] = gnorm[d0 * 32 + r32];
    bf16* Ow = Orow0 + (size_t)(rb * 32) * 1024 + r32;
#pragma unroll
    for (int r = 0; r < 16; ++r) { const int orow = crow(r, hi);
#pragma unroll
      for (int d0 = 0; d0 < 4; ++d0) Ow[(size_t)orow * 1024 + d0 * 32] = (bf16)f2bf(o[d0][r] * ss[r] * gn[d0]); }
  }
  __syncthreads();
}
#undef KSWZ
#undef SBAR
}

namespace gla {
constexpr int P72 = 72;
constexpr int L_TOT = 0, L_DL = 2048, L_QT = 4096, L_KT = L_QT + 64 * P72 * 2, L_KDT = L_KT + 64 * P72 * 2, L_A = L_KDT + 64 * P72 * 2, L_VT = L_A + 64 * P72 * 2, L_END = L_VT + 128 * P72 * 2;
static_assert(L_END <= RING_BYTES, "gla LDS map");
__device__ __forceinline__ int crow(int r, int hi) { return (r & 3) + 8 * (r >> 2) + 4 * hi; }
__device__ __forceinline__ float logsig(float z) { return fminf(z, 0.f) - __logf(1.f + __expf(-fabsf(z))); }
__device__ __forceinline__ bf16x8 ldsfrag(const LAS unsigned char* img, int row, int k0) { return *(const LAS bf16x8*)(img + (row * P72 + k0) * 2); }

#define G1IN_DECL(p) float p##z[8]; unsigned p##qk[8]; bf16x8 p##v0, p##v1; float p##bal
#define G1IN_ARGS(p) p##z, p##qk, p##v0, p##v1, p##bal
__device__ __forceinline__ void g1_load(float (&z)[8], unsigned (&qk)[8], bf16x8& v0, bf16x8& v1, float& bal, int c, int h, const bf16* ACT, const float* LOGA, const float* balpha) {
    const int tid = fresh_tid(), lane = tid & 63, t0 = 8 * (tid >> 6), row0 = 64 * c;
    bal = balpha[h * 64 + lane];
#pragma unroll
    for (int i = 0; i < 8; ++i) z[i] = LOGA[(size_t)(row0 + t0 + i) * 256 + h * 64 + lane];
#pragma unroll
    for (int i = 0; i < 8; ++i) { const bf16* ap = ACT + (size_t)(row0 + t0 + i) * NIN + h * 64 + lane; qk[i] = (unsigned)ap[0] | ((unsigned)ap[256] << 16); }
    { const int s = tid >> 4, jc = (tid & 15) * 8; v0 = *(const bf16x8*)(ACT + (size_t)(row0 + s) * NIN + 768 + h * 128 + jc); v1 = *(const bf16x8*)(ACT + (size_t)(row0 + 32 + s) * NIN + 768 + h * 128 + jc); }
}
__device__ __forceinline__ void g1_unit(LAS unsigned char* lds, const float (&inz)[8], const unsigned (&inqk)[8], const bf16x8& inv0, const bf16x8& inv1, const float& inbal, int c, int h, int layer,
                                        float* UT, float* Dw, float* OI, bf16* QT, bf16* SCT, const float* state_in  , float* state_out  ) {
    const int tid = fresh_tid(), wid = __builtin_amdgcn_readfirstlane(tid >> 6), lane = tid & 63, r = lane & 31, hh = lane >> 5;
    const int row0 = 64 * c;
    LAS float* TOT = (LAS float*)(lds + L_TOT); LAS float* DL = (LAS float*)(lds + L_DL);
    LAS unsigned char* Qi = lds + L_QT; LAS unsigned char* Ki = lds + L_KT; LAS unsigned char* KDi = lds + L_KDT; LAS unsigned char* Ai = lds + L_A; LAS unsigned char* Vi = lds + L_VT;
    { const int d = lane, tg = wid, t0 = 8 * tg;
      const float bal = inbal;
      float cs[8]; float run = 0.f;
#pragma unroll
      for (int i = 0; i < 8; ++i) { const float z = inz[i] + bal; run += logsig(z) * 0.0625f; cs[i] = run; }
      float qv[8], kv[8];
#pragma unroll
      for (int i = 0; i < 8; ++i) { qv[i] = bf2f((unsigned short)(inqk[i] & 0xffffu)); kv[i] = bf2f((unsigned short)(inqk[i] >> 16)); }
      TOT[tg * 64 + d] = run;
#pragma unroll
      for (int k = 0; k < 2; ++k) { const int ci = tid + 512 * k, s = ci >> 4, jc = (ci & 15) * 8;
        const bf16x8 v = k ? inv1 : inv0;
#pragma unroll
        for (int e = 0; e < 8; ++e) *(LAS short*)(Vi + ((jc + e) * P72 + s) * 2) = v[e]; }
      __syncthreads();
      float off = 0.f, blast = 0.f;
#pragma unroll
      for (int g2 = 0; g2 < 8; ++g2) { const float tv = TOT[g2 * 64 + d]; blast += tv; if (g2 < tg) off += tv; }
      unsigned kd[4];
      float kdf[8];
#pragma unroll
      for (int i = 0; i < 8; ++i) { const float b = off + cs[i]; const float eb = __expf(b);
        const float qt = qv[i] * 0.125f * eb, kt = kv[i] * __expf(-b); kdf[i] = kv[i] * __expf(blast - b);
        const unsigned short qb = (unsigned short)f2bf(qt);
        *(LAS unsigned short*)(Qi + ((t0 + i) * P72 + d) * 2) = qb; *(LAS unsigned short*)(Ki + ((t0 + i) * P72 + d) * 2) = (unsigned short)f2bf(kt);
        QT[(size_t)(row0 + t0 + i) * 256 + h * 64 + d] = qb; }
#pragma unroll
      for (int i = 0; i < 4; ++i) kd[i] = pk2(kdf[2 * i], kdf[2 * i + 1]);
      *(LAS v4u*)(KDi + (d * P72 + t0) * 2) = (v4u){kd[0], kd[1], kd[2], kd[3]};
      if (tg == 0) { const float Dd = __expf(blast); DL[d] = Dd; Dw[(size_t)(c * 4 + h) * 64 + d] = Dd; }
    }
    __syncthreads();
    if (wid < 3) { const int sb = (wid == 2), tb = (wid >= 1); f32x16 acc = {};
#pragma unroll
      for (int kk = 0; kk < 4; ++kk) acc = __builtin_amdgcn_mfma_f32_32x32x16_bf16(ldsfrag(Ki, sb * 32 + r, kk * 16 + 8 * hh), ldsfrag(Qi, tb * 32 + r, kk * 16 + 8 * hh), acc, 0, 0, 0);
      const int t = tb * 32 + r;
#pragma unroll
      for (int q = 0; q < 4; ++q) { const int s0 = sb * 32 + 8 * q + 4 * hh; float v[4];
#pragma unroll
        for (int e = 0; e < 4; ++e) v[e] = (s0 + e <= t) ? acc[4 * q + e] : 0.f;
        *(LAS v2u*)(Ai + (t * P72 + s0) * 2) = (v2u){pk2(v[0], v[1]), pk2(v[2], v[3])}; }
    } else if (wid == 3) {
#pragma unroll
      for (int q = 0; q < 4; ++q) *(LAS v2u*)(Ai + (r * P72 + 32 + 8 * q + 4 * hh) * 2) = (v2u){0u, 0u};
    } else {
      const int jb = wid - 4, j = jb * 32 + r;
#pragma unroll
      for (int db = 0; db < 2; ++db) { f32x16 acc = {};
#pragma unroll
        for (int kk = 0; kk < 4; ++kk) acc = __builtin_amdgcn_mfma_f32_32x32x16_bf16(ldsfrag(KDi, db * 32 + r, kk * 16 + 8 * hh), ldsfrag(Vi, j, kk * 16 + 8 * hh), acc, 0, 0, 0);
        if (c < NPCH) {
#pragma unroll
          for (int q = 0; q < 4; ++q) { const int d0 = db * 32 + 8 * q + 4 * hh;
            *(f32x4*)(UT + ((size_t)(c * 4 + h) * 128 + j) * 64 + d0) = (f32x4){acc[4 * q], acc[4 * q + 1], acc[4 * q + 2], acc[4 * q + 3]}; }
        } else { const int b = c - NPCH; const size_t sbase = (size_t)(b * 4 + h) * 8192;
#pragma unroll
          for (int q = 0; q < 4; ++q) { const int d0 = db * 32 + 8 * q + 4 * hh; float si[4];
#pragma unroll
            for (int e = 0; e < 4; ++e) { si[e] = state_in[sbase + (size_t)(d0 + e) * 128 + j]; state_out[sbase + (size_t)(d0 + e) * 128 + j] = DL[d0 + e] * si[e] + acc[4 * q + e]; }
            *(v2u*)(SCT + ((size_t)(c * 4 + h) * 128 + j) * 64 + d0) = (v2u){pk2(si[0], si[1]), pk2(si[2], si[3])}; }
        }
      }
    }
    __syncthreads();
    { const int jb = wid >> 1, tb = wid & 1; f32x16 acc = {};
#pragma unroll
      for (int kk = 0; kk < 4; ++kk) acc = __builtin_amdgcn_mfma_f32_32x32x16_bf16(ldsfrag(Vi, jb * 32 + r, kk * 16 + 8 * hh), ldsfrag(Ai, tb * 32 + r, kk * 16 + 8 * hh), acc, 0, 0, 0);
      float* op = OI + (size_t)(row0 + tb * 32 + r) * 512 + h * 128 + jb * 32 + 4 * hh;
#pragma unroll
      for (int q = 0; q < 4; ++q) *(f32x4*)(op + 8 * q) = (f32x4){acc[4 * q], acc[4 * q + 1], acc[4 * q + 2], acc[4 * q + 3]}; }
    __syncthreads();
}

__device__ __forceinline__ void g2_group(LAS unsigned char* lds, int eg, const float* UT, const float* Dw, bf16* SCT, float* gout  ) {
    const int tid = fresh_tid(); const int el = tid & 127, seg = tid >> 7; const int e = eg * 128 + el; const int h = e >> 13, j = (e >> 6) & 127, d = e & 63;
    LAS float* PL = (LAS float*)lds;
    const size_t ustride = 4 * 128 * 64, dstride = 4 * 64;
    const float* up = UT + ((size_t)h * 128 + j) * 64 + d + (size_t)(64 * seg) * ustride; const float* dp = Dw + h * 64 + d + (size_t)(64 * seg) * dstride;
    float P = 1.f, L = 0.f;
#pragma unroll 32
    for (int cc = 0; cc < 64; ++cc) { const float Dv = dp[(size_t)cc * dstride], Uv = up[(size_t)cc * ustride]; L = fmaf(Dv, L, Uv); P *= Dv; }
    PL[(seg * 128 + el) * 2] = P; PL[(seg * 128 + el) * 2 + 1] = L;
    __syncthreads();
    float S = 0.f;
    for (int s2 = 0; s2 < seg; ++s2) S = fmaf(PL[(s2 * 128 + el) * 2], S, PL[(s2 * 128 + el) * 2 + 1]);
    bf16* sp = SCT + ((size_t)h * 128 + j) * 64 + d + (size_t)(64 * seg) * ustride;
#pragma unroll 32
    for (int cc = 0; cc < 64; ++cc) { const float Dv = dp[(size_t)cc * dstride], Uv = up[(size_t)cc * ustride]; sp[(size_t)cc * ustride] = (bf16)f2bf(S); S = fmaf(Dv, S, Uv); }
    if (seg == 3) gout[((size_t)h * 64 + d) * 128 + j] = S;
    __syncthreads();
}

__device__ __forceinline__ void g3_unit(LAS float* part, int c, int h, const bf16* ACT, const float* OI, const bf16* QT, const bf16* SCT, const float* gnorm  , bf16* MIX) {
    const int tid = fresh_tid(), wid = __builtin_amdgcn_readfirstlane(tid >> 6), lane = tid & 63, r = lane & 31, hh = lane >> 5;
    const int jb = wid >> 1, tb = wid & 1; const int row = 64 * c + tb * 32 + r;
    f32x16 acc = {};
    const bf16* ap = SCT + ((size_t)(c * 4 + h) * 128 + jb * 32 + r) * 64 + 8 * hh; const bf16* bp = QT + (size_t)row * 256 + h * 64 + 8 * hh;
#pragma unroll
    for (int kk = 0; kk < 4; ++kk) acc = __builtin_amdgcn_mfma_f32_32x32x16_bf16(*(const bf16x8*)(ap + kk * 16), *(const bf16x8*)(bp + kk * 16), acc, 0, 0, 0);
    const int j0 = jb * 32 + 4 * hh;
    const float* oip = OI + (size_t)row * 512 + h * 128 + j0;
    float ss = 0.f;
#pragma unroll
    for (int q = 0; q < 4; ++q) { const f32x4 oi = *(const f32x4*)(oip + 8 * q);
#pragma unroll
      for (int e = 0; e < 4; ++e) { acc[4 * q + e] += oi[e]; ss += acc[4 * q + e] * acc[4 * q + e]; } }
    ss += __shfl_xor(ss, 32);
    if (hh == 0) part[wid * 32 + r] = ss;
    __syncthreads();
    const float tot = part[tb * 32 + r] + part[(tb + 2) * 32 + r] + part[(tb + 4) * 32 + r] + part[(tb + 6) * 32 + r];
    const float rstd = 1.f / sqrtf(tot * (1.f / 128.f) + RMS_EPS);
    const bf16* gp = ACT + (size_t)row * NIN + 1280 + h * 128 + j0; bf16* mp = MIX + (size_t)row * 1024 + h * 128 + j0;
#pragma unroll
    for (int q = 0; q < 4; ++q) { const v2u gg = *(const v2u*)(gp + 8 * q); const f32x4 gn = *(const f32x4*)(gnorm + j0 + 8 * q);
      float gv[4] = {bf2f((unsigned short)(gg.x & 0xffffu)), bf2f((unsigned short)(gg.x >> 16)), bf2f((unsigned short)(gg.y & 0xffffu)), bf2f((unsigned short)(gg.y >> 16))}; float y[4];
#pragma unroll
      for (int e = 0; e < 4; ++e) { const float sg = gv[e] / (1.f + __expf(-gv[e])); y[e] = acc[4 * q + e] * rstd * gn[e] * sg; }
      *(v2u*)(mp + 8 * q) = (v2u){pk2(y[0], y[1]), pk2(y[2], y[3])}; }
    __syncthreads();
}
}

namespace mini {
__device__ __forceinline__ int crow(int r, int hi) { return (r & 3) + 8 * (r >> 2) + 4 * hi; }
template <int K>
__device__ __forceinline__ void piece(LAS unsigned char* lds, int p, const bf16* A  , const bf16* Bt, const float* src  , float* dst  , bf16* xb  , float* rowsq  ) {
    const int tid = fresh_tid(), wid = __builtin_amdgcn_readfirstlane(tid >> 6), lane = tid & 63, r = lane & 31, hh = lane >> 5;
    const int r0 = (p >> 4) * 64, c0 = (p & 15) * 64;
    constexpr int KW = K / 8, NS = KW / 16;
    static_assert(KW % 16 == 0, "K / 8 must be a multiple of 16");
    const bf16* ap = A + (size_t)(r0 + r) * K + wid * KW + 8 * hh; const bf16* bp = Bt + (size_t)(c0 + r) * K + wid * KW + 8 * hh;
    f32x16 acc[2][2] = {};
    constexpr int U = (NS % 11 == 0) ? 11 : 8;
    static_assert(NS % U == 0, "batching");
    for (int kb = 0; kb < NS; kb += U) {
        bf16x8 a0[U], a1[U], b0[U], b1[U];
#pragma unroll
        for (int u = 0; u < U; ++u) { a0[u] = *(const bf16x8*)(ap + (kb + u) * 16); a1[u] = *(const bf16x8*)(ap + (size_t)32 * K + (kb + u) * 16);
                                      b0[u] = *(const bf16x8*)(bp + (kb + u) * 16); b1[u] = *(const bf16x8*)(bp + (size_t)32 * K + (kb + u) * 16); }
#pragma unroll
        for (int u = 0; u < U; ++u) {
            acc[0][0] = __builtin_amdgcn_mfma_f32_32x32x16_bf16(a0[u], b0[u], acc[0][0], 0, 0, 0); acc[0][1] = __builtin_amdgcn_mfma_f32_32x32x16_bf16(a0[u], b1[u], acc[0][1], 0, 0, 0);
            acc[1][0] = __builtin_amdgcn_mfma_f32_32x32x16_bf16(a1[u], b0[u], acc[1][0], 0, 0, 0); acc[1][1] = __builtin_amdgcn_mfma_f32_32x32x16_bf16(a1[u], b1[u], acc[1][1], 0, 0, 0); }
    }
    LAS float* P = (LAS float*)lds;
#pragma unroll
    for (int i = 0; i < 2; ++i)
#pragma unroll
        for (int j = 0; j < 2; ++j)
#pragma unroll
            for (int q = 0; q < 16; ++q) P[(((wid * 2 + i) * 2 + j) * 16 + q) * 64 + lane] = acc[i][j][q];
    __syncthreads();
    float vv[8];
#pragma unroll
    for (int q = 0; q < 8; ++q) { const int e = tid + 512 * q;
        float s = 0.f;
#pragma unroll
        for (int w = 0; w < 8; ++w) s += P[w * 4096 + e];
        const int ln = e & 63, reg = (e >> 6) & 15, j = (e >> 10) & 1, i = e >> 11;
        const int row = r0 + 32 * i + crow(reg, ln >> 5), col = c0 + 32 * j + (ln & 31);
        const float v = src[(size_t)row * 1024 + col] + s;
        dst[(size_t)row * 1024 + col] = v; xb[(size_t)row * 1024 + col] = (bf16)f2bf(v); vv[q] = v; }
#pragma unroll
    for (int q = 0; q < 8; ++q) { if (q & 2) continue;
        float sq = vv[q] * vv[q] + vv[q + 2] * vv[q + 2]; sq += __shfl_xor(sq, 1); sq += __shfl_xor(sq, 2); sq += __shfl_xor(sq, 4); sq += __shfl_xor(sq, 8); sq += __shfl_xor(sq, 16);
        const int e = tid + 512 * q, ln = e & 63, reg = (e >> 6) & 15, i = e >> 11; const int row = r0 + 32 * i + crow(reg, ln >> 5);
        if ((ln & 31) == 0) rowsq[(size_t)row * 16 + (p & 15)] = sq; }
    __syncthreads();
}
}

__global__ void __launch_bounds__(NWAVES * 64, 2) hymba_fwd(Args args) {
    extern __shared__ __attribute__((aligned(16))) unsigned char lds[];
    Frame F;
    F.lds = (LAS unsigned char*)lds;
    for (int u = threadIdx.x; u < (LDS_BYTES - LDSCTL_OFF) / 4; u += NWAVES * 64) ((LAS unsigned*)(F.lds + LDSCTL_OFF))[u] = 0u;
    __syncthreads();
    if (threadIdx.x == 0) { LAS unsigned long long* t = (LAS unsigned long long*)(F.lds + PTAB_OFF);
#pragma unroll
        for (int i = 0; i < 18; ++i) t[i] = (unsigned long long)args.in[i];
        t[18] = (unsigned long long)args.out; t[19] = (unsigned long long)args.ws; }
    __syncthreads();
#define CTL_ ((gu32*)(wsp(F) + WS_CTL))
    (void)xcd_barrier_post((unsigned*)(CTL_ + CW_BAR), (volatile LAS unsigned*)(F.lds + MISC_OFF) + 8);
#define GRID_BAR() do { XcdBarrier b_; b_.bar = (unsigned*)(CTL_ + CW_BAR); b_.x = xb_xcc_id(); b_.st = (volatile LAS unsigned*)(F.lds + MISC_OFF) + 8; xcd_barrier(b_); } while (0)

#define WSB(off) (wsp(F) + (off))
#define X_ ((float*)WSB(WS_X))
#define XN_ ((bf16*)WSB(WS_XN))
#define ACT_ ((bf16*)WSB(WS_ACT))
#define MIX_ ((bf16*)WSB(WS_MIX))
#define HB_ ((bf16*)WSB(WS_H))
#define LOGA_ ((float*)WSB(WS_LOGA))

#ifndef SKIP_P0
    p0_prologue(F);
#endif
    rows_to_bf16_sq(F, inp(F, 0), inp(F, 1), XN_, (float*)WSB(WS_RSQ));
    GRID_BAR();

    for (int l = 0; l < DEPTH; ++l) {
#define WL_ (WSB(WS_W) + (size_t)l * W_LAYER)
#define SRCP_ (l == 0 ? inp(F, 0) : (const float*)X_)
#define SRCS_ (l == 0 ? inp(F, 1) : (const float*)X_ + (size_t)SEQ * DM)
#ifndef SKIP_IN
        { pg8::Gemm g{XN_, (const bf16*)(WL_ + WO_IN), M, NIN, DM}; pg8::StaticOrder S; S.init(M, NIN, grid_n(), (int)blockIdx.x);
          rstd_prepass(F, S, (const float*)WSB(WS_RSQ) + (size_t)(2 * l) * M * 16);
          pg8::EpiIn E{wsp(F), outp(F), l, WS_ACT, WS_LOGA, (const LAS float*)(F.lds + RSTD_OFF)};
          pg8::gemm_phase<pg8::EpiIn, pg8::StaticOrder, true, true>(F.lds + RING_OFF, g, S, E);
#if defined(PROBE_DUP_GEMM) || defined(PROBE_DUP_IN)
          __syncthreads(); pg8::gemm_phase<pg8::EpiIn, pg8::StaticOrder, true, true>(F.lds + RING_OFF, g, S, E);
#endif
        }
#endif
        GRID_BAR();
#ifndef SKIP_G1
        { G1IN_DECL(gA); G1IN_DECL(gB); const int G_ = grid_n(); int u = blockIdx.x; constexpr int NU = NCHUNK * 4;
#define G1_LOAD(gx, uu) gla::g1_load(G1IN_ARGS(gx), (uu) >> 2, (uu) & 3, ACT_, LOGA_, inp(F, 7) + (size_t)l * 256)
#define G1_RUN(gx, uu) gla::g1_unit(F.lds + RING_OFF, G1IN_ARGS(gx), (uu) >> 2, (uu) & 3, l, (float*)WSB(WS_U), (float*)WSB(WS_D), (float*)WSB(WS_OI), (bf16*)WSB(WS_QT), (bf16*)WSB(WS_SC), \
                         inp(F, 4) + (size_t)l * DECB * 4 * 8192, outp(F) + OG_S + (size_t)l * DECB * 4 * 8192)
#define CLAMPU(x) ((x) < NU ? (x) : NU - 1)
          G1_LOAD(gA, CLAMPU(u));
          for (; u < NU; u += 2 * G_) {
            G1_LOAD(gB, CLAMPU(u + G_));
            G1_RUN(gA, u);
            if (u + G_ < NU) { G1_LOAD(gA, CLAMPU(u + 2 * G_)); G1_RUN(gB, u + G_); } }
#undef CLAMPU
#undef G1_LOAD
#undef G1_RUN
        }
#endif
        GRID_BAR();
#ifdef PROBE_DUP_GLA
        for (int rep_ = 0; rep_ < 2; ++rep_)
#endif
        for (int eg = blockIdx.x; eg < 256; eg += grid_n())
#ifndef SKIP_G2
            gla::g2_group(F.lds + RING_OFF, eg, (const float*)WSB(WS_U), (const float*)WSB(WS_D), (bf16*)WSB(WS_SC), outp(F) + OG_P + (size_t)l * 4 * 8192);
#endif
            ;
        GRID_BAR();
        att::attn_setup(F.lds + RING_OFF, inp(F, 17), inp(F, 9) + (size_t)l * 256, l);
#ifdef PROBE_DUP_ATT
        for (int rep = 0; rep < 2; ++rep)
#else
        const int rep = 0;
#endif
        for (int it = 0;; ++it) {
            if (it == 0) __syncthreads();
            volatile LAS int* slot = (volatile LAS int*)(F.lds + MISC_OFF) + 16 + (it & 1);
            if (threadIdx.x == 0) *slot = (int)__hip_atomic_fetch_add((unsigned*)(CTL_ + CW_QUEUE + 64 * (l + 4 * rep)), 1u, __ATOMIC_RELAXED, __HIP_MEMORY_SCOPE_AGENT);
            __syncthreads();
            const int idx = __builtin_amdgcn_readfirstlane(*slot);
            if (idx >= 64 + 512 + NCHUNK * 4) break;
            if (idx < 64) { const int b = idx >> 2, h = idx & 3;
                const float* kc = inp(F, 2) + ((size_t)(l * DECB + b) * PAST) * 512 + h * 128; const float* vc = inp(F, 3) + ((size_t)(l * DECB + b) * PAST) * 512 + h * 128;
                const float* kn = outp(F) + OK_S + ((size_t)(l * DECB + b) * 64) * 512 + h * 128; const float* vn = outp(F) + OV_S + ((size_t)(l * DECB + b) * 64) * 512 + h * 128;
#ifndef SKIP_AS
                att::attn_unit_sample(F.lds + RING_OFF, kc, vc, kn, vn, ACT_ + (size_t)(SEQ + 64 * b) * NIN + 1792 + h * 128, MIX_ + (size_t)(SEQ + 64 * b) * DM + 512 + h * 128,
                                      PAST, h, inp(F, 10) + (size_t)l * 128);
#endif
            } else if (idx < 576) { const int i = idx - 64, u = 127 - (i >> 2), h = i & 3;
#ifndef SKIP_AP
                att::attn_unit_prompt(F.lds + RING_OFF, ACT_ + 2304 + h * 128, ACT_ + 2816 + h * 128, ACT_ + (size_t)(128 * u) * NIN + 1792 + h * 128,
                                      MIX_ + (size_t)(128 * u) * DM + 512 + h * 128, 2 * u + 2, 128 * u, h, inp(F, 10) + (size_t)l * 128);
#endif
            } else { const int i = idx - 576;
#ifndef SKIP_G3
                gla::g3_unit((LAS float*)(F.lds + RING_OFF + att::OFF_G3), i >> 2, i & 3, ACT_, (const float*)WSB(WS_OI), (const bf16*)WSB(WS_QT), (const bf16*)WSB(WS_SC), inp(F, 8) + (size_t)l * 128, MIX_);
#endif
            }
        }
        GRID_BAR();
#ifndef SKIP_OUT
        { pg8::Gemm g{MIX_, (const bf16*)(WL_ + WO_OUT), SEQ, DM, DM}; pg8::StaticOrder S; S.init(SEQ, DM, grid_n(), (int)blockIdx.x);
          pg8::EpiRes E{SRCP_, SRCS_, X_, XN_, (float*)WSB(WS_RSQ) + (size_t)(1 + 2 * l) * M * 16};
          pg8::gemm_phase<pg8::EpiRes, pg8::StaticOrder, true, true>(F.lds + RING_OFF, g, S, E);
#ifdef PROBE_DUP_GEMM
          __syncthreads(); pg8::EpiRes E2{SRCP_, SRCS_, (float*)WSB(WS_H), XN_, (float*)WSB(WS_OI)}; pg8::gemm_phase<pg8::EpiRes, pg8::StaticOrder, true, true>(F.lds + RING_OFF, g, S, E2);
#endif
          __syncthreads();
          for (int p = blockIdx.x; p < 256; p += grid_n())
              mini::piece<DM>(F.lds + RING_OFF, p, MIX_ + (size_t)SEQ * DM, (const bf16*)(WL_ + WO_OUT), SRCS_, X_ + (size_t)SEQ * DM, XN_ + (size_t)SEQ * DM, (float*)WSB(WS_RSQ) + ((size_t)(1 + 2 * l) * M + SEQ) * 16);
        }
#endif
        GRID_BAR();
#ifndef SKIP_F1
        { pg8::Gemm g{XN_, (const bf16*)(WL_ + WO_F1), M, NF1, DM}; pg8::StaticOrder S; S.init(M, NF1, grid_n(), (int)blockIdx.x);
          rstd_prepass(F, S, (const float*)WSB(WS_RSQ) + (size_t)(1 + 2 * l) * M * 16);
          pg8::EpiSwi E{HB_, DFF, (const LAS float*)(F.lds + RSTD_OFF)};
          pg8::gemm_phase<pg8::EpiSwi, pg8::StaticOrder, true, true>(F.lds + RING_OFF, g, S, E);
#if defined(PROBE_DUP_GEMM) || defined(PROBE_DUP_F1)
          __syncthreads(); pg8::gemm_phase<pg8::EpiSwi, pg8::StaticOrder, true, true>(F.lds + RING_OFF, g, S, E);
#endif
        }
#endif
        GRID_BAR();
#ifndef SKIP_F2
        { pg8::Gemm g{HB_, (const bf16*)(WL_ + WO_F2), SEQ, DM, DFF}; pg8::StaticOrder S; S.init(SEQ, DM, grid_n(), (int)blockIdx.x);
          pg8::EpiRes E{X_, X_ + (size_t)SEQ * DM, X_, XN_, (float*)WSB(WS_RSQ) + (size_t)(2 + 2 * l) * M * 16};
#ifdef PROBE_DUP_GEMM
          { pg8::EpiRes E2{X_, X_ + (size_t)SEQ * DM, (float*)WSB(WS_ACT), XN_, (float*)WSB(WS_OI)}; pg8::gemm_phase<pg8::EpiRes, pg8::StaticOrder, true, true>(F.lds + RING_OFF, g, S, E2); __syncthreads(); }
#endif
          pg8::gemm_phase<pg8::EpiRes, pg8::StaticOrder, true, true>(F.lds + RING_OFF, g, S, E);
          __syncthreads();
          for (int p = blockIdx.x; p < 256; p += grid_n())
              mini::piece<DFF>(F.lds + RING_OFF, p, HB_ + (size_t)SEQ * DFF, (const bf16*)(WL_ + WO_F2), X_ + (size_t)SEQ * DM, X_ + (size_t)SEQ * DM, XN_ + (size_t)SEQ * DM, (float*)WSB(WS_RSQ) + ((size_t)(2 + 2 * l) * M + SEQ) * 16);
        }
#endif
        GRID_BAR();
    }
    norm_rows_f32(F, X_, inp(F, 16), outp(F) + OY);
}

extern "C" void kernel_launch(void* const* d_in, const int* in_sizes, int n_in, void* d_out, int out_size, void* d_ws, size_t ws_size, hipStream_t stream) {
    static int grid = 0;
    if (grid == 0) {
        if (n_in != 18 || (size_t)out_size != OUT_TOTAL || ws_size < WS_END) { fprintf(stderr, "kernel_launch: shape mismatch n_in %d out %d ws %zu\n", n_in, out_size, ws_size); grid = -1; return; }
        int dev = 0, cus = 0, per_cu = 0;
        if (hipGetDevice(&dev) != hipSuccess || hipDeviceGetAttribute(&cus, hipDeviceAttributeMultiprocessorCount, dev) != hipSuccess) { grid = -1; return; }
        if (hipFuncSetAttribute((const void*)hymba_fwd, hipFuncAttributeMaxDynamicSharedMemorySize, LDS_BYTES) != hipSuccess) { fprintf(stderr, "kernel_launch: hipFuncSetAttribute failed\n"); grid = -1; return; }
        if (hipOccupancyMaxActiveBlocksPerMultiprocessor(&per_cu, (const void*)hymba_fwd, NWAVES * 64, LDS_BYTES) != hipSuccess || per_cu < 1)
            fprintf(stderr, "kernel_launch: occupancy query reports %d\n", per_cu);
        (void)hipGetLastError();
        grid = cus;
    }
    if (grid < 0) return;
    if (hipMemsetAsync((char*)d_ws + WS_CTL, 0, CTL_ZERO_BYTES, stream) != hipSuccess) return;
    Args a{};
    for (int i = 0; i < 18; ++i) a.in[i] = (const float*)d_in[i];
    a.out = (float*)d_out; a.ws = (unsigned char*)d_ws;
    hipLaunchKernelGGL(hymba_fwd, dim3(grid), dim3(NWAVES * 64), LDS_BYTES, stream, a);
    const hipError_t le = hipPeekAtLastError();
    if (le != hipSuccess) fprintf(stderr, "kernel_launch: launch failed: %s\n", hipGetErrorName(le));
}
```

Before: 5.019 ms.

## Keep residual stream in bf16, restructure diff-attention softmax and PV pipeline

The fp32 residual copy X is dropped and the bf16 normalized-input buffer now serves as the residual stream, read back and accumulated in bf16. Several GLA intermediates (U, OI) also drop to bf16. In the attention kernel, the row-sum is computed with an extra MFMA against a ones vector, and the running max is folded into QK^T through an extra MFMA term. V is quad-buffered with interleaved fragment loads. Probe macros are added. The goal is to cut memory traffic and VALU work, at the cost of residual precision loss across layers.

```diff
diff --git a/kernel.hip b/kernel.hip
--- a/kernel.hip
+++ b/kernel.hip
@@ -38,6 +38,9 @@
     const float s = ((a[0] + a[1]) + (a[2] + a[3])) + ((b[0] + b[1]) + (b[2] + b[3])) + (((c[0] + c[1]) + (c[2] + c[3])) + ((d[0] + d[1]) + (d[2] + d[3])));
     return 1.f / sqrtf(s * (1.f / 1024.f) + 1e-6f);
 }
+#ifndef EPI_REP
+#define EPI_REP 1
+#endif
 constexpr int IN_N = 3328;
 constexpr int PROMPT_ROWS = 16384;
 
@@ -54,6 +57,7 @@
             const size_t b = samp ? (isv ? (size_t)87162880 : (size_t)85065728) + (size_t)layer * 524288 : (isv ? (size_t)51380224 : (size_t)17825792) + (size_t)layer * 8388608;
             fo = out + b + (size_t)(row0 - (samp ? PROMPT_ROWS : 0)) * 512 + ((pn - 9) & 1) * 256 + cl0; }
         bf16_t* ab = (bf16_t*)(ws + act_off) + (size_t)row0 * IN_N + pn * BM + cl0;
+        for (int rep_ = 0; rep_ < EPI_REP; ++rep_) { asm volatile("" ::: "memory");
         const float qsc = (pn == 7 || pn == 8) ? 0.18033688011112042f : 1.f;
 #pragma unroll
         for (int ai = 0; ai < 2; ++ai)
@@ -63,8 +67,9 @@
 #pragma unroll
                 for (int bj = 0; bj < 2; ++bj) { f32x4 v0 = acc[ai][bj][m][0] * rs, v1 = acc[ai][bj][m][1] * rs;
                     u32x4 w; w.x = cvt_pk_bf16(v0[0], v0[1]); w.y = cvt_pk_bf16(v0[2], v0[3]); w.z = cvt_pk_bf16(v1[0], v1[1]); w.w = cvt_pk_bf16(v1[2], v1[3]);
-                    *(u32x4*)(ab + ro * IN_N + bj * HALF) = w;
+                    if (pn != 2) *(u32x4*)(ab + ro * IN_N + bj * HALF) = w;
                     if (fo) { *(f32x4*)(fo + ro * fld + bj * HALF) = v0; *(f32x4*)(fo + ro * fld + bj * HALF + 4) = v1; } } }
+        }
     }
 };
 
@@ -73,6 +78,7 @@
     bf16_t* H; int ldh; const PG8_LAS float* rstd;
     __device__ __forceinline__ void operator()(const f32x4 (&acc)[2][2][4][2], const Unit& u, int wr, int wc, int fr, int fq, int ui) const {
         const int row0 = u.pm * BM + wr * 64 + fr; bf16_t* hb = H + (size_t)row0 * ldh + u.pn * HALF + wc * 32 + 8 * fq;
+        for (int rep_ = 0; rep_ < EPI_REP; ++rep_) { asm volatile("" ::: "memory");
 #pragma unroll
         for (int ai = 0; ai < 2; ++ai)
 #pragma unroll
@@ -81,25 +87,27 @@
                 u32x4 w; w.x = cvt_pk_bf16(silu_f(g0[0]) * u0[0], silu_f(g0[1]) * u0[1]); w.y = cvt_pk_bf16(silu_f(g0[2]) * u0[2], silu_f(g0[3]) * u0[3]);
                 w.z = cvt_pk_bf16(silu_f(g1[0]) * u1[0], silu_f(g1[1]) * u1[1]); w.w = cvt_pk_bf16(silu_f(g1[2]) * u1[2], silu_f(g1[3]) * u1[3]);
                 *(u32x4*)(hb + (size_t)(ai * HALF + m * 16) * ldh) = w; }
+        }
     }
 };
 
 struct EpiRes {
     static constexpr bool PERM = true, AFTER_DRAIN = false;
-    const float* srcp; const float* srcs; float* dst; bf16_t* xb; float* rowsq;
+    bf16_t* xb; float* rowsq;
     __device__ __forceinline__ void operator()(const f32x4 (&acc)[2][2][4][2], const Unit& u, int wr, int wc, int fr, int fq, int ui) const {
         const int row0 = u.pm * BM + wr * 64 + fr; const int c0 = u.pn * BM + wc * 32 + 8 * fq;
-        const bool samp = (u.pm >= PROMPT_ROWS / BM);
-        const float* sb = (samp ? srcs + (size_t)(row0 - PROMPT_ROWS) * 1024 : srcp + (size_t)row0 * 1024) + c0;
-        float* db = dst + (size_t)row0 * 1024 + c0; bf16_t* xbb = xb + (size_t)row0 * 1024 + c0;
+        bf16_t* xbb = xb + (size_t)row0 * 1024 + c0;
 #pragma unroll
         for (int ai = 0; ai < 2; ++ai)
 #pragma unroll
             for (int m = 0; m < 4; ++m) { const size_t ro = (size_t)(ai * HALF + m * 16) * 1024; float sq = 0.f;
 #pragma unroll
-                for (int bj = 0; bj < 2; ++bj) { const f32x4 s0 = *(const f32x4*)(sb + ro + bj * HALF), s1 = *(const f32x4*)(sb + ro + bj * HALF + 4);
-                    const f32x4 v0 = s0 + acc[ai][bj][m][0], v1 = s1 + acc[ai][bj][m][1];
-                    *(f32x4*)(db + ro + bj * HALF) = v0; *(f32x4*)(db + ro + bj * HALF + 4) = v1;
+                for (int bj = 0; bj < 2; ++bj) { const u32x4 s = *(const u32x4*)(xbb + ro + bj * HALF);
+                    f32x4 v0, v1;
+                    v0[0] = __builtin_bit_cast(float, s.x << 16) + acc[ai][bj][m][0][0]; v0[1] = __builtin_bit_cast(float, s.x & 0xffff0000u) + acc[ai][bj][m][0][1];
+                    v0[2] = __builtin_bit_cast(float, s.y << 16) + acc[ai][bj][m][0][2]; v0[3] = __builtin_bit_cast(float, s.y & 0xffff0000u) + acc[ai][bj][m][0][3];
+                    v1[0] = __builtin_bit_cast(float, s.z << 16) + acc[ai][bj][m][1][0]; v1[1] = __builtin_bit_cast(float, s.z & 0xffff0000u) + acc[ai][bj][m][1][1];
+                    v1[2] = __builtin_bit_cast(float, s.w << 16) + acc[ai][bj][m][1][2]; v1[3] = __builtin_bit_cast(float, s.w & 0xffff0000u) + acc[ai][bj][m][1][3];
                     sq += (v0[0] * v0[0] + v0[1] * v0[1]) + (v0[2] * v0[2] + v0[3] * v0[3]) + (v1[0] * v1[0] + v1[1] * v1[1]) + (v1[2] * v1[2] + v1[3] * v1[3]);
                     u32x4 w; w.x = cvt_pk_bf16(v0[0], v0[1]); w.y = cvt_pk_bf16(v0[2], v0[3]); w.z = cvt_pk_bf16(v1[0], v1[1]); w.w = cvt_pk_bf16(v1[2], v1[3]);
                     *(u32x4*)(xbb + ro + bj * HALF) = w; }
@@ -442,17 +450,19 @@
         if (lane_ < 16) rowsq[(size_t)m * 16 + lane_] = lane_ == 0 ? s : 0.f;
     }
 }
-__device__ __forceinline__ void norm_rows_f32(Frame& F, const float* src, const float* g, float* out) {
+__device__ __forceinline__ void norm_rows_f32(Frame& F, const bf16* src, const float* g, float* out) {
     const int tid_ = fresh_tid(), lane_ = tid_ & 63, wave_ = __builtin_amdgcn_readfirstlane(tid_ >> 6);
     const int gw = vcu_id() * NWAVES + wave_, NGW = grid_n() * NWAVES;
     f32x4 gv[4];
 #pragma unroll
     for (int j = 0; j < 4; ++j) gv[j] = ((const GAS f32x4*)g)[lane_ + 64 * j];
     for (int m = gw; m < M; m += NGW) {
-        const GAS f32x4* xr = (const GAS f32x4*)(src + (size_t)m * DM) + lane_;
+        const GAS v2u* xr = (const GAS v2u*)(src + (size_t)m * DM) + lane_;
         f32x4 v[4]; float s = 0.f;
 #pragma unroll
-        for (int j = 0; j < 4; ++j) { v[j] = xr[64 * j]; s += (v[j].x * v[j].x + v[j].y * v[j].y) + (v[j].z * v[j].z + v[j].w * v[j].w); }
+        for (int j = 0; j < 4; ++j) { const v2u w = xr[64 * j]; v[j].x = __builtin_bit_cast(float, w.x << 16); v[j].y = __builtin_bit_cast(float, w.x & 0xffff0000u);
+            v[j].z = __builtin_bit_cast(float, w.y << 16); v[j].w = __builtin_bit_cast(float, w.y & 0xffff0000u);
+            s += (v[j].x * v[j].x + v[j].y * v[j].y) + (v[j].z * v[j].z + v[j].w * v[j].w); }
         const float rstd = 1.f / sqrtf(wave_sum(s) * (1.f / DM) + RMS_EPS);
         GAS f32x4* o = (GAS f32x4*)(out + (size_t)m * DM) + lane_;
 #pragma unroll
@@ -468,6 +478,16 @@
     __syncthreads();
 }
 
+#ifdef PROBE_EXTRA_BARRIER
+#define PROBE_XBAR asm volatile("s_barrier" ::: "memory")
+#else
+#define PROBE_XBAR do {} while (0)
+#endif
+#ifdef PROBE_EXTRA_EXP
+#define PROBE_XEXP(x) do { float t_; asm volatile("v_exp_f32 %0, %1" : "=v"(t_) : "v"(x)); } while (0)
+#else
+#define PROBE_XEXP(x) do {} while (0)
+#endif
 namespace att {
 typedef float f32x8 __attribute__((ext_vector_type(8)));
 typedef unsigned u32x4 __attribute__((ext_vector_type(4)));
@@ -475,7 +495,7 @@
 constexpr int SHM_V = 16384, SHM_K = 16384;
 constexpr int OFF_V = 0, OFF_K = 2 * SHM_V;
 constexpr int RK = 0, RV = 3 * SHM_K;
-constexpr int OFF_WS = 6 * SHM_K, OFF_TAB = OFF_WS + 2048, TAB_N = 384, OFF_LAM = OFF_TAB + 4 * TAB_N * 4, OFF_G3 = OFF_LAM + 256, OFF_QL = OFF_G3 + 1024, OFF_END = OFF_QL + 4 * 4096;
+constexpr int OFF_WS = 7 * SHM_K, OFF_TAB = OFF_WS + 2048, TAB_N = 384, OFF_LAM = OFF_TAB + 4 * TAB_N * 4, OFF_G3 = OFF_LAM + 256, OFF_END = OFF_G3 + 1024;
 static_assert(OFF_END <= RING_BYTES, "attention LDS map");
 #define KSWZ(row, colB) ((row) * 256 + ((colB) ^ (((row) & 7) << 4)))
 #define SBAR() __builtin_amdgcn_sched_barrier(0)
@@ -558,6 +578,32 @@
 __device__ __forceinline__ void pv_d0(f32x16* o, const LAS char* vb, bf16x8 pa0, bf16x8 pa1, bf16x8 pa2, bf16x8 pa3) {
   pv_one<0>(o[0], vb, pa0, pa1, pa2, pa3); pv_one<1>(o[1], vb, pa0, pa1, pa2, pa3); pv_one<2>(o[2], vb, pa0, pa1, pa2, pa3); pv_one<3>(o[3], vb, pa0, pa1, pa2, pa3);
 }
+template <int KS> __device__ __forceinline__ void pv_kstep(f32x16* o, const LAS char* vb, bf16x8 pa) {
+  const s16x4 l0 = tr_read<v_rd_off(0, KS, 0)>(vb), h0 = tr_read<v_rd_off(0, KS, 1)>(vb), l1 = tr_read<v_rd_off(1, KS, 0)>(vb), h1 = tr_read<v_rd_off(1, KS, 1)>(vb);
+  const s16x4 l2 = tr_read<v_rd_off(2, KS, 0)>(vb), h2 = tr_read<v_rd_off(2, KS, 1)>(vb), l3 = tr_read<v_rd_off(3, KS, 0)>(vb), h3 = tr_read<v_rd_off(3, KS, 1)>(vb);
+#define PK(L, H) (bf16x8){L[0], L[1], L[2], L[3], H[0], H[1], H[2], H[3]}
+  o[0] = __builtin_amdgcn_mfma_f32_32x32x16_bf16(pa, PK(l0, h0), o[0], 0, 0, 0);
+  o[1] = __builtin_amdgcn_mfma_f32_32x32x16_bf16(pa, PK(l1, h1), o[1], 0, 0, 0);
+  o[2] = __builtin_amdgcn_mfma_f32_32x32x16_bf16(pa, PK(l2, h2), o[2], 0, 0, 0);
+  o[3] = __builtin_amdgcn_mfma_f32_32x32x16_bf16(pa, PK(l3, h3), o[3], 0, 0, 0);
+#undef PK
+}
+struct VF { s16x4 l0, h0, l1, h1, l2, h2, l3, h3; };
+template <int KS> __device__ __forceinline__ void vf_load(VF& f, const LAS char* vb) {
+  f.l0 = tr_read<v_rd_off(0, KS, 0)>(vb); f.h0 = tr_read<v_rd_off(0, KS, 1)>(vb); f.l1 = tr_read<v_rd_off(1, KS, 0)>(vb); f.h1 = tr_read<v_rd_off(1, KS, 1)>(vb);
+  f.l2 = tr_read<v_rd_off(2, KS, 0)>(vb); f.h2 = tr_read<v_rd_off(2, KS, 1)>(vb); f.l3 = tr_read<v_rd_off(3, KS, 0)>(vb); f.h3 = tr_read<v_rd_off(3, KS, 1)>(vb);
+}
+__device__ __forceinline__ void vf_mma(f32x16* o, const VF& f, bf16x8 pa) {
+#define PK(L, H) (bf16x8){L[0], L[1], L[2], L[3], H[0], H[1], H[2], H[3]}
+  o[0] = __builtin_amdgcn_mfma_f32_32x32x16_bf16(pa, PK(f.l0, f.h0), o[0], 0, 0, 0);
+  o[1] = __builtin_amdgcn_mfma_f32_32x32x16_bf16(pa, PK(f.l1, f.h1), o[1], 0, 0, 0);
+  o[2] = __builtin_amdgcn_mfma_f32_32x32x16_bf16(pa, PK(f.l2, f.h2), o[2], 0, 0, 0);
+  o[3] = __builtin_amdgcn_mfma_f32_32x32x16_bf16(pa, PK(f.l3, f.h3), o[3], 0, 0, 0);
+#undef PK
+}
+__device__ __forceinline__ void pv_ks(f32x16* o, const LAS char* vb, bf16x8 pa0, bf16x8 pa1, bf16x8 pa2, bf16x8 pa3) {
+  pv_kstep<0>(o, vb, pa0); pv_kstep<1>(o, vb, pa1); pv_kstep<2>(o, vb, pa2); pv_kstep<3>(o, vb, pa3);
+}
 
 __device__ __forceinline__ int t5_bucket(int rel) {
   const int ret = rel > 0 ? 16 : 0; const int n = rel < 0 ? -rel : rel;
@@ -587,8 +633,9 @@
   LAS char* K_lds = (LAS char*)lds + RK; LAS char* V_lds = (LAS char*)lds + RV;
   LAS float* wsf = (LAS float*)(lds + OFF_WS) + wid * 64; LAS float* li_l = wsf; LAS float* al_l = wsf + 32;
   const LAS float* tab = (const LAS float*)(lds + OFF_TAB) + h * TAB_N;
-  float mhat = 0.f, l_reg = 0.f; f32x16 o[4] = {}; bf16x8 qr[4];
-  f32x16 negm = {};
+  float mhat = 0.f; f32x16 o[4] = {}; f32x16 osum = {}; bf16x8 qr[4];
+  const bf16x8 kx = {(short)(hi == 0 ? (short)0xBF80 : (short)0), 0, 0, 0, 0, 0, 0, 0};
+  bf16x8 qx = {0, 0, 0, 0, 0, 0, 0, 0};
   const bf16* Qw = Qrow0 + (size_t)(rb * 32 + r32) * 3328 + g * 64 + hi * 8;
 #pragma unroll
   for (int d0 = 0; d0 < 4; ++d0) qr[d0] = *reinterpret_cast<const bf16x8*>(Qw + d0 * 16);
@@ -605,54 +652,63 @@
     glds16(vb_ + VSO(p_), (unsigned)__builtin_amdgcn_readfirstlane((int)(vl0 + (unsigned)((so) + pw + p_ * 1024)))); } while (0)
 #define WAITBAR(j) do { if ((j) + 2 < NT) asm volatile("s_waitcnt vmcnt(4)\n\ts_barrier" ::: "memory"); else asm volatile("s_waitcnt vmcnt(0)\n\ts_barrier" ::: "memory"); } while (0)
 #define RESC(a) do { if (__any((a) < 1.f)) { if (hi == 0) al_l[r32] = (a); asm volatile("s_waitcnt lgkmcnt(0)" ::: "memory"); \
-    _Pragma("unroll") for (int d = 0; d < 4; ++d) _Pragma("unroll") for (int r = 0; r < 16; ++r) o[d][r] *= al_l[crow(r, hi)]; } } while (0)
-#define QKT(P0, P1, Ks) do { const LAS char* ks_ = (Ks); _Pragma("unroll") for (int d0 = 0; d0 < 4; ++d0) { const int cb = ((g * 4 + d0) * 16 + hi * 8) * 2; \
+    _Pragma("unroll") for (int d = 0; d < 4; ++d) _Pragma("unroll") for (int r = 0; r < 16; ++r) o[d][r] *= al_l[crow(r, hi)]; \
+    _Pragma("unroll") for (int r = 0; r < 16; ++r) osum[r] *= al_l[crow(r, hi)]; } } while (0)
+#define QKT(P0, P1, Ks) do { const LAS char* ks_ = (Ks); P0 = __builtin_amdgcn_mfma_f32_32x32x16_bf16(kx, qx, (f32x16){}, 0, 0, 0); P1 = __builtin_amdgcn_mfma_f32_32x32x16_bf16(kx, qx, (f32x16){}, 0, 0, 0); \
+    _Pragma("unroll") for (int d0 = 0; d0 < 4; ++d0) { const int cb = ((g * 4 + d0) * 16 + hi * 8) * 2; \
       const bf16x8 b0 = *(const LAS bf16x8*)(ks_ + KSWZ(r32, cb)); const bf16x8 b1 = *(const LAS bf16x8*)(ks_ + KSWZ(32 + r32, cb)); \
-      if (d0 == 0) { P0 = __builtin_amdgcn_mfma_f32_32x32x16_bf16(b0, qr[0], negm, 0, 0, 0); P1 = __builtin_amdgcn_mfma_f32_32x32x16_bf16(b1, qr[0], negm, 0, 0, 0); } \
-      else { P0 = __builtin_amdgcn_mfma_f32_32x32x16_bf16(b0, qr[d0], P0, 0, 0, 0); P1 = __builtin_amdgcn_mfma_f32_32x32x16_bf16(b1, qr[d0], P1, 0, 0, 0); } } } while (0)
-#define PARTIAL(P0, P1, AL, FIRST) do { const float rm_ = rowmax32(P0, P1); AL = 1.f; \
-    if ((FIRST) || __any(rm_ > THRL)) { const float dl_ = (FIRST) ? rm_ : fmaxf(rm_, 0.f); mhat += dl_; \
+      P0 = __builtin_amdgcn_mfma_f32_32x32x16_bf16(b0, qr[d0], P0, 0, 0, 0); P1 = __builtin_amdgcn_mfma_f32_32x32x16_bf16(b1, qr[d0], P1, 0, 0, 0); } } while (0)
+#define PARTIAL(P0, P1, AL, FIRST, RMV) do { const float rm_ = (RMV); AL = 1.f; \
+    if ((FIRST) || __any(rm_ > THRL)) { asm volatile("; reference moves" ::: "memory"); \
+      const float nm_ = bf2f((unsigned short)f2bf(mhat + ((FIRST) ? rm_ : fmaxf(rm_, 0.f)))); const float dl_ = nm_ - mhat; mhat = nm_; \
       _Pragma("unroll") for (int r = 0; r < 16; ++r) { P0[r] -= dl_; P1[r] -= dl_; } \
-      _Pragma("unroll") for (int r = 0; r < 16; ++r) negm[r] = -mhat; \
-      if (!(FIRST)) { AL = __builtin_amdgcn_exp2f(-dl_); l_reg *= AL; } } \
-    _Pragma("unroll") for (int r = 0; r < 16; ++r) P0[r] = __builtin_amdgcn_exp2f(P0[r]); } while (0)
-#define FINISH(P0, P1) do { _Pragma("unroll") for (int r = 0; r < 16; ++r) P1[r] = __builtin_amdgcn_exp2f(P1[r]); \
-    { float ps_ = 0.f; _Pragma("unroll") for (int r = 0; r < 16; ++r) ps_ += P0[r]; _Pragma("unroll") for (int r = 0; r < 16; ++r) ps_ += P1[r]; \
-      auto rr_ = __builtin_amdgcn_permlane32_swap(__float_as_uint(ps_), __float_as_uint(ps_), false, false); l_reg += __uint_as_float(rr_[0]) + __uint_as_float(rr_[1]); } \
-    PK4_(P0, 0, pa0); PK4_(P0, 8, pa1); PK4_(P1, 0, pa2); PK4_(P1, 8, pa3); } while (0)
+      qx[0] = (short)(hi == 0 ? (short)(__float_as_uint(mhat) >> 16) : (short)0); \
+      if (!(FIRST)) { AL = __builtin_amdgcn_exp2f(-dl_); } } \
+    _Pragma("unroll") for (int r = 0; r < 16; ++r) { PROBE_XEXP(P0[r]); PROBE_XEXP(P1[r]); P0[r] = __builtin_amdgcn_exp2f(P0[r]); } } while (0)
 #define PK4_(P, BASE, OUT) do { unsigned a0 = cvtpk(P[BASE + 0], P[BASE + 1]), a1 = cvtpk(P[BASE + 2], P[BASE + 3]);   \
     unsigned b0 = cvtpk(P[BASE + 4], P[BASE + 5]), b1 = cvtpk(P[BASE + 6], P[BASE + 7]);                              \
     auto r0 = __builtin_amdgcn_permlane32_swap(a0, b0, false, false); auto r1 = __builtin_amdgcn_permlane32_swap(a1, b1, false, false); \
     u32x4 w = {r0[0], r1[0], r0[1], r1[1]}; OUT = __builtin_bit_cast(bf16x8, w); } while (0)
-#define PV(vp) do { const LAS char* vp_ = (vp); pv_d0(o, vp_, pa0, pa1, pa2, pa3); } while (0)
 #define BIASMASK(P0, P1, j) do { if ((j) >= NT - 4) { const bool msk_ = ((j) == NT - 1 && rb < 2); \
     if (msk_) { _Pragma("unroll") for (int r = 0; r < 16; ++r) { P0[r] = -1e30f; P1[r] = -1e30f; } } \
     else { const int base_ = 64 * (j) - qpos + 255 + 4 * hi; \
       _Pragma("unroll") for (int r = 0; r < 16; ++r) { const int i0_ = base_ + (r & 3) + 8 * (r >> 2); P0[r] += tab[i0_]; P1[r] += tab[i0_ + 32]; } } } } while (0)
 #define ROT() do { const int t_ = s0; s0 = s1; s1 = s2; s2 = t_; } while (0)
   const LAS char* vrd = V_lds + v_rd_base(lane);
-  f32x16 pA0, pA1, pB0, pB1; float alA = 1.f, alB = 1.f; bf16x8 pa0, pa1, pa2, pa3;
+#define ONESMMA(pa) osum = __builtin_amdgcn_mfma_f32_32x32x16_bf16(pa, ones, osum, 0, 0, 0)
+#define FINISH_PV(P0, P1, vp, C0, C1, RM) do { const LAS char* vp_ = (vp); VF fa_, fb_; \
+    vf_load<0>(fa_, vp_); \
+    _Pragma("unroll") for (int r = 0; r < 16; ++r) P1[r] = __builtin_amdgcn_exp2f(P1[r]); \
+    bf16x8 pa_; PK4_(P0, 0, pa_); vf_load<1>(fb_, vp_); vf_mma(o, fa_, pa_); ONESMMA(pa_); \
+    PK4_(P0, 8, pa_); vf_load<2>(fa_, vp_); vf_mma(o, fb_, pa_); ONESMMA(pa_); \
+    RM = rowmax32(C0, C1); \
+    PK4_(P1, 0, pa_); vf_load<3>(fb_, vp_); vf_mma(o, fa_, pa_); ONESMMA(pa_); \
+    PK4_(P1, 8, pa_); vf_mma(o, fb_, pa_); ONESMMA(pa_); } while (0)
+  const bf16x8 ones = {16256, 16256, 16256, 16256, 16256, 16256, 16256, 16256};
+  f32x16 pA0, pA1, pB0, pB1; float alA = 1.f, alB = 1.f, rmx;
   int s0 = 2 * SHM_K, s1 = 0, s2 = SHM_K;
   asm volatile("s_waitcnt vmcnt(0)" ::: "memory");
-  DMA_K(0, 0); DMA_K(1, SHM_K); DMA_V(0, 0);
-  WAITBAR(0); DMA_K(2, s0); DMA_V(1, s2);
-  QKT(pA0, pA1, K_lds + s1); BIASMASK(pA0, pA1, 0); PARTIAL(pA0, pA1, alA, true);
+  if (wid >= 4) __builtin_amdgcn_s_setprio(1);
+#define VS(t) (((t) & 3) * SHM_V)
+  DMA_K(0, 0); DMA_V(0, VS(0)); DMA_K(1, SHM_K); DMA_V(1, VS(1));
+  WAITBAR(0); DMA_K(2, s0); DMA_V(2, VS(2));
+  QKT(pA0, pA1, K_lds + s1); BIASMASK(pA0, pA1, 0); rmx = rowmax32(pA0, pA1); PARTIAL(pA0, pA1, alA, true, rmx);
   ROT();
-  for (int j = 1; j + 1 < NT; j += 2) {
-    WAITBAR(j); if (j + 2 < NT) DMA_K(j + 2, s0); DMA_V(j + 1, s2);
-    QKT(pB0, pB1, K_lds + s1); FINISH(pA0, pA1);
-    PV(vrd + s0); BIASMASK(pB0, pB1, j); PARTIAL(pB0, pB1, alB, false); RESC(alB);
-    ROT();
-    WAITBAR(j + 1); if (j + 3 < NT) DMA_K(j + 3, s0); if (j + 2 < NT) DMA_V(j + 2, s2);
-    QKT(pA0, pA1, K_lds + s1); FINISH(pB0, pB1);
-    PV(vrd + s0); BIASMASK(pA0, pA1, j + 1); PARTIAL(pA0, pA1, alA, false); RESC(alA);
-    ROT();
-  }
+#define HALFSTEP(C0, C1, Q0, Q1, ALC, jj, BAND) do { \
+    if (BAND) { WAITBAR(jj); if ((jj) + 2 < NT) { DMA_K((jj) + 2, s0); DMA_V((jj) + 2, VS((jj) + 2)); } } \
+    else { asm volatile("s_waitcnt vmcnt(4)\n\ts_barrier" ::: "memory"); DMA_K((jj) + 2, s0); DMA_V((jj) + 2, VS((jj) + 2)); } \
+    QKT(C0, C1, K_lds + s1); PROBE_XBAR; \
+    if (BAND) { BIASMASK(C0, C1, jj); } \
+    FINISH_PV(Q0, Q1, vrd + VS((jj) - 1), C0, C1, rmx); \
+    PARTIAL(C0, C1, ALC, false, rmx); RESC(ALC); ROT(); } while (0)
+  int j = 1;
+  for (; j + 1 < NT - 4; j += 2) { HALFSTEP(pB0, pB1, pA0, pA1, alB, j, false); HALFSTEP(pA0, pA1, pB0, pB1, alA, j + 1, false); }
+  for (; j + 1 < NT; j += 2) { HALFSTEP(pB0, pB1, pA0, pA1, alB, j, true); HALFSTEP(pA0, pA1, pB0, pB1, alA, j + 1, true); }
+#undef HALFSTEP
   WAITBAR(NT - 1);
-  QKT(pB0, pB1, K_lds + s1); FINISH(pA0, pA1);
-  PV(vrd + s0); BIASMASK(pB0, pB1, NT - 1); PARTIAL(pB0, pB1, alB, false); RESC(alB);
-  FINISH(pB0, pB1);
-  PV(vrd + s1);
+  QKT(pB0, pB1, K_lds + s1); BIASMASK(pB0, pB1, NT - 1);
+  FINISH_PV(pA0, pA1, vrd + VS(NT - 2), pB0, pB1, rmx); PARTIAL(pB0, pB1, alB, false, rmx); RESC(alB);
+  FINISH_PV(pB0, pB1, vrd + VS(NT - 1), pB0, pB1, rmx);
 #undef DMA_K
 #undef DMA_V
 #undef KSO
@@ -661,16 +717,16 @@
 #undef RESC
 #undef BIASMASK
 #undef ROT
+#undef VS
 #undef QKT
 #undef PARTIAL
-#undef FINISH
+#undef FINISH_PV
+#undef ONESMMA
 #undef PK4_
-#undef PV
-  if (hi == 0) li_l[r32] = l_reg;
-  asm volatile("s_waitcnt lgkmcnt(0)" ::: "memory");
+  __builtin_amdgcn_s_setprio(0);
   float rli[16];
 #pragma unroll
-  for (int r = 0; r < 16; ++r) rli[r] = __builtin_amdgcn_rcpf(li_l[crow(r, hi)]);
+  for (int r = 0; r < 16; ++r) rli[r] = __builtin_amdgcn_rcpf(osum[r]);
   __syncthreads();
   LAS float* X = (LAS float*)lds + rb * 4096 + lane;
   if (g == 1) {
@@ -818,7 +874,7 @@
     { const int s = tid >> 4, jc = (tid & 15) * 8; v0 = *(const bf16x8*)(ACT + (size_t)(row0 + s) * NIN + 768 + h * 128 + jc); v1 = *(const bf16x8*)(ACT + (size_t)(row0 + 32 + s) * NIN + 768 + h * 128 + jc); }
 }
 __device__ __forceinline__ void g1_unit(LAS unsigned char* lds, const float (&inz)[8], const unsigned (&inqk)[8], const bf16x8& inv0, const bf16x8& inv1, const float& inbal, int c, int h, int layer,
-                                        float* UT, float* Dw, float* OI, bf16* QT, bf16* SCT, const float* state_in  , float* state_out  ) {
+                                        bf16* UT, float* Dw, bf16* OI, bf16* QT, bf16* SCT, const float* state_in  , float* state_out  ) {
     const int tid = fresh_tid(), wid = __builtin_amdgcn_readfirstlane(tid >> 6), lane = tid & 63, r = lane & 31, hh = lane >> 5;
     const int row0 = 64 * c;
     LAS float* TOT = (LAS float*)(lds + L_TOT); LAS float* DL = (LAS float*)(lds + L_DL);
@@ -876,7 +932,7 @@
         if (c < NPCH) {
 #pragma unroll
           for (int q = 0; q < 4; ++q) { const int d0 = db * 32 + 8 * q + 4 * hh;
-            *(f32x4*)(UT + ((size_t)(c * 4 + h) * 128 + j) * 64 + d0) = (f32x4){acc[4 * q], acc[4 * q + 1], acc[4 * q + 2], acc[4 * q + 3]}; }
+            *(v2u*)(UT + ((size_t)(c * 4 + h) * 128 + j) * 64 + d0) = (v2u){pk2(acc[4 * q], acc[4 * q + 1]), pk2(acc[4 * q + 2], acc[4 * q + 3])}; }
         } else { const int b = c - NPCH; const size_t sbase = (size_t)(b * 4 + h) * 8192;
 #pragma unroll
           for (int q = 0; q < 4; ++q) { const int d0 = db * 32 + 8 * q + 4 * hh; float si[4];
@@ -890,32 +946,32 @@
     { const int jb = wid >> 1, tb = wid & 1; f32x16 acc = {};
 #pragma unroll
       for (int kk = 0; kk < 4; ++kk) acc = __builtin_amdgcn_mfma_f32_32x32x16_bf16(ldsfrag(Vi, jb * 32 + r, kk * 16 + 8 * hh), ldsfrag(Ai, tb * 32 + r, kk * 16 + 8 * hh), acc, 0, 0, 0);
-      float* op = OI + (size_t)(row0 + tb * 32 + r) * 512 + h * 128 + jb * 32 + 4 * hh;
-#pragma unroll
-      for (int q = 0; q < 4; ++q) *(f32x4*)(op + 8 * q) = (f32x4){acc[4 * q], acc[4 * q + 1], acc[4 * q + 2], acc[4 * q + 3]}; }
-    __syncthreads();
-}
-
-__device__ __forceinline__ void g2_group(LAS unsigned char* lds, int eg, const float* UT, const float* Dw, bf16* SCT, float* gout  ) {
+      bf16* op = OI + (size_t)(row0 + tb * 32 + r) * 512 + h * 128 + jb * 32 + 4 * hh;
+#pragma unroll
+      for (int q = 0; q < 4; ++q) *(v2u*)(op + 8 * q) = (v2u){pk2(acc[4 * q], acc[4 * q + 1]), pk2(acc[4 * q + 2], acc[4 * q + 3])}; }
+    __syncthreads();
+}
+
+__device__ __forceinline__ void g2_group(LAS unsigned char* lds, int eg, const bf16* UT, const float* Dw, bf16* SCT, float* gout  ) {
     const int tid = fresh_tid(); const int el = tid & 127, seg = tid >> 7; const int e = eg * 128 + el; const int h = e >> 13, j = (e >> 6) & 127, d = e & 63;
     LAS float* PL = (LAS float*)lds;
     const size_t ustride = 4 * 128 * 64, dstride = 4 * 64;
-    const float* up = UT + ((size_t)h * 128 + j) * 64 + d + (size_t)(64 * seg) * ustride; const float* dp = Dw + h * 64 + d + (size_t)(64 * seg) * dstride;
+    const bf16* up = UT + ((size_t)h * 128 + j) * 64 + d + (size_t)(64 * seg) * ustride; const float* dp = Dw + h * 64 + d + (size_t)(64 * seg) * dstride;
     float P = 1.f, L = 0.f;
 #pragma unroll 32
-    for (int cc = 0; cc < 64; ++cc) { const float Dv = dp[(size_t)cc * dstride], Uv = up[(size_t)cc * ustride]; L = fmaf(Dv, L, Uv); P *= Dv; }
+    for (int cc = 0; cc < 64; ++cc) { const float Dv = dp[(size_t)cc * dstride], Uv = bf2f(up[(size_t)cc * ustride]); L = fmaf(Dv, L, Uv); P *= Dv; }
     PL[(seg * 128 + el) * 2] = P; PL[(seg * 128 + el) * 2 + 1] = L;
     __syncthreads();
     float S = 0.f;
     for (int s2 = 0; s2 < seg; ++s2) S = fmaf(PL[(s2 * 128 + el) * 2], S, PL[(s2 * 128 + el) * 2 + 1]);
     bf16* sp = SCT + ((size_t)h * 128 + j) * 64 + d + (size_t)(64 * seg) * ustride;
 #pragma unroll 32
-    for (int cc = 0; cc < 64; ++cc) { const float Dv = dp[(size_t)cc * dstride], Uv = up[(size_t)cc * ustride]; sp[(size_t)cc * ustride] = (bf16)f2bf(S); S = fmaf(Dv, S, Uv); }
+    for (int cc = 0; cc < 64; ++cc) { const float Dv = dp[(size_t)cc * dstride], Uv = bf2f(up[(size_t)cc * ustride]); sp[(size_t)cc * ustride] = (bf16)f2bf(S); S = fmaf(Dv, S, Uv); }
     if (seg == 3) gout[((size_t)h * 64 + d) * 128 + j] = S;
     __syncthreads();
 }
 
-__device__ __forceinline__ void g3_unit(LAS float* part, int c, int h, const bf16* ACT, const float* OI, const bf16* QT, const bf16* SCT, const float* gnorm  , bf16* MIX) {
+__device__ __forceinline__ void g3_unit(LAS float* part, int c, int h, const bf16* ACT, const bf16* OI, const bf16* QT, const bf16* SCT, const float* gnorm  , bf16* MIX) {
     const int tid = fresh_tid(), wid = __builtin_amdgcn_readfirstlane(tid >> 6), lane = tid & 63, r = lane & 31, hh = lane >> 5;
     const int jb = wid >> 1, tb = wid & 1; const int row = 64 * c + tb * 32 + r;
     f32x16 acc = {};
@@ -923,10 +979,11 @@
 #pragma unroll
     for (int kk = 0; kk < 4; ++kk) acc = __builtin_amdgcn_mfma_f32_32x32x16_bf16(*(const bf16x8*)(ap + kk * 16), *(const bf16x8*)(bp + kk * 16), acc, 0, 0, 0);
     const int j0 = jb * 32 + 4 * hh;
-    const float* oip = OI + (size_t)row * 512 + h * 128 + j0;
+    const bf16* oip = OI + (size_t)row * 512 + h * 128 + j0;
     float ss = 0.f;
 #pragma unroll
-    for (int q = 0; q < 4; ++q) { const f32x4 oi = *(const f32x4*)(oip + 8 * q);
+    for (int q = 0; q < 4; ++q) { const v2u ow = *(const v2u*)(oip + 8 * q);
+      const float oi[4] = {__builtin_bit_cast(float, ow.x << 16), __builtin_bit_cast(float, ow.x & 0xffff0000u), __builtin_bit_cast(float, ow.y << 16), __builtin_bit_cast(float, ow.y & 0xffff0000u)};
 #pragma unroll
       for (int e = 0; e < 4; ++e) { acc[4 * q + e] += oi[e]; ss += acc[4 * q + e] * acc[4 * q + e]; } }
     ss += __shfl_xor(ss, 32);
@@ -948,7 +1005,7 @@
 namespace mini {
 __device__ __forceinline__ int crow(int r, int hi) { return (r & 3) + 8 * (r >> 2) + 4 * hi; }
 template <int K>
-__device__ __forceinline__ void piece(LAS unsigned char* lds, int p, const bf16* A  , const bf16* Bt, const float* src  , float* dst  , bf16* xb  , float* rowsq  ) {
+__device__ __forceinline__ void piece(LAS unsigned char* lds, int p, const bf16* A  , const bf16* Bt, bf16* xb  , float* rowsq  ) {
     const int tid = fresh_tid(), wid = __builtin_amdgcn_readfirstlane(tid >> 6), lane = tid & 63, r = lane & 31, hh = lane >> 5;
     const int r0 = (p >> 4) * 64, c0 = (p & 15) * 64;
     constexpr int KW = K / 8, NS = KW / 16;
@@ -983,8 +1040,8 @@
         for (int w = 0; w < 8; ++w) s += P[w * 4096 + e];
         const int ln = e & 63, reg = (e >> 6) & 15, j = (e >> 10) & 1, i = e >> 11;
         const int row = r0 + 32 * i + crow(reg, ln >> 5), col = c0 + 32 * j + (ln & 31);
-        const float v = src[(size_t)row * 1024 + col] + s;
-        dst[(size_t)row * 1024 + col] = v; xb[(size_t)row * 1024 + col] = (bf16)f2bf(v); vv[q] = v; }
+        const float v = bf2f(xb[(size_t)row * 1024 + col]) + s;
+        xb[(size_t)row * 1024 + col] = (bf16)f2bf(v); vv[q] = v; }
 #pragma unroll
     for (int q = 0; q < 8; ++q) { if (q & 2) continue;
         float sq = vv[q] * vv[q] + vv[q + 2] * vv[q + 2]; sq += __shfl_xor(sq, 1); sq += __shfl_xor(sq, 2); sq += __shfl_xor(sq, 4); sq += __shfl_xor(sq, 8); sq += __shfl_xor(sq, 16);
@@ -1007,7 +1064,11 @@
     __syncthreads();
 #define CTL_ ((gu32*)(wsp(F) + WS_CTL))
     (void)xcd_barrier_post((unsigned*)(CTL_ + CW_BAR), (volatile LAS unsigned*)(F.lds + MISC_OFF) + 8);
+#ifdef PROBE_DUP_BAR
+#define GRID_BAR() do { XcdBarrier b_; b_.bar = (unsigned*)(CTL_ + CW_BAR); b_.x = xb_xcc_id(); b_.st = (volatile LAS unsigned*)(F.lds + MISC_OFF) + 8; xcd_barrier(b_); xcd_barrier(b_); } while (0)
+#else
 #define GRID_BAR() do { XcdBarrier b_; b_.bar = (unsigned*)(CTL_ + CW_BAR); b_.x = xb_xcc_id(); b_.st = (volatile LAS unsigned*)(F.lds + MISC_OFF) + 8; xcd_barrier(b_); } while (0)
+#endif
 
 #define WSB(off) (wsp(F) + (off))
 #define X_ ((float*)WSB(WS_X))
@@ -1041,7 +1102,7 @@
 #ifndef SKIP_G1
         { G1IN_DECL(gA); G1IN_DECL(gB); const int G_ = grid_n(); int u = blockIdx.x; constexpr int NU = NCHUNK * 4;
 #define G1_LOAD(gx, uu) gla::g1_load(G1IN_ARGS(gx), (uu) >> 2, (uu) & 3, ACT_, LOGA_, inp(F, 7) + (size_t)l * 256)
-#define G1_RUN(gx, uu) gla::g1_unit(F.lds + RING_OFF, G1IN_ARGS(gx), (uu) >> 2, (uu) & 3, l, (float*)WSB(WS_U), (float*)WSB(WS_D), (float*)WSB(WS_OI), (bf16*)WSB(WS_QT), (bf16*)WSB(WS_SC), \
+#define G1_RUN(gx, uu) gla::g1_unit(F.lds + RING_OFF, G1IN_ARGS(gx), (uu) >> 2, (uu) & 3, l, (bf16*)WSB(WS_U), (float*)WSB(WS_D), (bf16*)WSB(WS_OI), (bf16*)WSB(WS_QT), (bf16*)WSB(WS_SC), \
                          inp(F, 4) + (size_t)l * DECB * 4 * 8192, outp(F) + OG_S + (size_t)l * DECB * 4 * 8192)
 #define CLAMPU(x) ((x) < NU ? (x) : NU - 1)
           G1_LOAD(gA, CLAMPU(u));
@@ -1060,7 +1121,7 @@
 #endif
         for (int eg = blockIdx.x; eg < 256; eg += grid_n())
 #ifndef SKIP_G2
-            gla::g2_group(F.lds + RING_OFF, eg, (const float*)WSB(WS_U), (const float*)WSB(WS_D), (bf16*)WSB(WS_SC), outp(F) + OG_P + (size_t)l * 4 * 8192);
+            gla::g2_group(F.lds + RING_OFF, eg, (const bf16*)WSB(WS_U), (const float*)WSB(WS_D), (bf16*)WSB(WS_SC), outp(F) + OG_P + (size_t)l * 4 * 8192);
 #endif
             ;
         GRID_BAR();
@@ -1088,24 +1149,25 @@
 #ifndef SKIP_AP
                 att::attn_unit_prompt(F.lds + RING_OFF, ACT_ + 2304 + h * 128, ACT_ + 2816 + h * 128, ACT_ + (size_t)(128 * u) * NIN + 1792 + h * 128,
                                       MIX_ + (size_t)(128 * u) * DM + 512 + h * 128, 2 * u + 2, 128 * u, h, inp(F, 10) + (size_t)l * 128);
+#ifdef PROBE_DUP_PROMPT
+                att::attn_unit_prompt(F.lds + RING_OFF, ACT_ + 2304 + h * 128, ACT_ + 2816 + h * 128, ACT_ + (size_t)(128 * u) * NIN + 1792 + h * 128,
+                                      MIX_ + (size_t)(128 * u) * DM + 512 + h * 128, 2 * u + 2, 128 * u, h, inp(F, 10) + (size_t)l * 128);
+#endif
 #endif
             } else { const int i = idx - 576;
 #ifndef SKIP_G3
-                gla::g3_unit((LAS float*)(F.lds + RING_OFF + att::OFF_G3), i >> 2, i & 3, ACT_, (const float*)WSB(WS_OI), (const bf16*)WSB(WS_QT), (const bf16*)WSB(WS_SC), inp(F, 8) + (size_t)l * 128, MIX_);
+                gla::g3_unit((LAS float*)(F.lds + RING_OFF + att::OFF_G3), i >> 2, i & 3, ACT_, (const bf16*)WSB(WS_OI), (const bf16*)WSB(WS_QT), (const bf16*)WSB(WS_SC), inp(F, 8) + (size_t)l * 128, MIX_);
 #endif
             }
         }
         GRID_BAR();
 #ifndef SKIP_OUT
         { pg8::Gemm g{MIX_, (const bf16*)(WL_ + WO_OUT), SEQ, DM, DM}; pg8::StaticOrder S; S.init(SEQ, DM, grid_n(), (int)blockIdx.x);
-          pg8::EpiRes E{SRCP_, SRCS_, X_, XN_, (float*)WSB(WS_RSQ) + (size_t)(1 + 2 * l) * M * 16};
+          pg8::EpiRes E{XN_, (float*)WSB(WS_RSQ) + (size_t)(1 + 2 * l) * M * 16};
           pg8::gemm_phase<pg8::EpiRes, pg8::StaticOrder, true, true>(F.lds + RING_OFF, g, S, E);
-#ifdef PROBE_DUP_GEMM
-          __syncthreads(); pg8::EpiRes E2{SRCP_, SRCS_, (float*)WSB(WS_H), XN_, (float*)WSB(WS_OI)}; pg8::gemm_phase<pg8::EpiRes, pg8::StaticOrder, true, true>(F.lds + RING_OFF, g, S, E2);
-#endif
           __syncthreads();
           for (int p = blockIdx.x; p < 256; p += grid_n())
-              mini::piece<DM>(F.lds + RING_OFF, p, MIX_ + (size_t)SEQ * DM, (const bf16*)(WL_ + WO_OUT), SRCS_, X_ + (size_t)SEQ * DM, XN_ + (size_t)SEQ * DM, (float*)WSB(WS_RSQ) + ((size_t)(1 + 2 * l) * M + SEQ) * 16);
+              mini::piece<DM>(F.lds + RING_OFF, p, MIX_ + (size_t)SEQ * DM, (const bf16*)(WL_ + WO_OUT), XN_ + (size_t)SEQ * DM, (float*)WSB(WS_RSQ) + ((size_t)(1 + 2 * l) * M + SEQ) * 16);
         }
 #endif
         GRID_BAR();
@@ -1122,19 +1184,16 @@
         GRID_BAR();
 #ifndef SKIP_F2
         { pg8::Gemm g{HB_, (const bf16*)(WL_ + WO_F2), SEQ, DM, DFF}; pg8::StaticOrder S; S.init(SEQ, DM, grid_n(), (int)blockIdx.x);
-          pg8::EpiRes E{X_, X_ + (size_t)SEQ * DM, X_, XN_, (float*)WSB(WS_RSQ) + (size_t)(2 + 2 * l) * M * 16};
-#ifdef PROBE_DUP_GEMM
-          { pg8::EpiRes E2{X_, X_ + (size_t)SEQ * DM, (float*)WSB(WS_ACT), XN_, (float*)WSB(WS_OI)}; pg8::gemm_phase<pg8::EpiRes, pg8::StaticOrder, true, true>(F.lds + RING_OFF, g, S, E2); __syncthreads(); }
-#endif
+          pg8::EpiRes E{XN_, (float*)WSB(WS_RSQ) + (size_t)(2 + 2 * l) * M * 16};
           pg8::gemm_phase<pg8::EpiRes, pg8::StaticOrder, true, true>(F.lds + RING_OFF, g, S, E);
           __syncthreads();
           for (int p = blockIdx.x; p < 256; p += grid_n())
-              mini::piece<DFF>(F.lds + RING_OFF, p, HB_ + (size_t)SEQ * DFF, (const bf16*)(WL_ + WO_F2), X_ + (size_t)SEQ * DM, X_ + (size_t)SEQ * DM, XN_ + (size_t)SEQ * DM, (float*)WSB(WS_RSQ) + ((size_t)(2 + 2 * l) * M + SEQ) * 16);
+              mini::piece<DFF>(F.lds + RING_OFF, p, HB_ + (size_t)SEQ * DFF, (const bf16*)(WL_ + WO_F2), XN_ + (size_t)SEQ * DM, (float*)WSB(WS_RSQ) + ((size_t)(2 + 2 * l) * M + SEQ) * 16);
         }
 #endif
         GRID_BAR();
     }
-    norm_rows_f32(F, X_, inp(F, 16), outp(F) + OY);
+    norm_rows_f32(F, XN_, inp(F, 16), outp(F) + OY);
 }
 
 extern "C" void kernel_launch(void* const* d_in, const int* in_sizes, int n_in, void* d_out, int out_size, void* d_ws, size_t ws_size, hipStream_t stream) {
```

After: 4.709 ms. 1.07x faster.
